# Performance work log

Measured on AMD Instinct MI355X. Metric: run time of the kernel, lower is better.

Reference implementation:

```python
"""Hybrid autoregressive decoder trunk: DEPTH post-norm (DeepNorm) layers.
Each layer, with alpha = (2*DEPTH)^(1/4):
  x <- LN1(alpha*x + 0.5*SwiGLU_1(x))                         (macaron half-step FFN)
  p  = x @ W_in   (one combined projection, columns partitioned among head groups)
  x <- LN2(alpha*x + concat[RWKV7(p_A), MultiScalePool(p_B), NSA(p_C)] @ W_out)
  x <- LN3(alpha*x + 0.5*SwiGLU_2(x))                         (macaron half-step FFN)
All token mixers are causal. Input x: (BATCH, SEQ, D_MODEL) float32.
Output: (BATCH, SEQ, D_MODEL).
"""
import numpy as np
import jax
import jax.numpy as jnp
from jax import lax

D_MODEL = 2048
BATCH = 4
SEQ = 4096
DEPTH = 4

F32 = jnp.float32
HEAD_DIM = 64
D_MIX = D_MODEL
D_RWKV = (3 * D_MIX) // 8
D_POOL = D_MIX // 4
D_NSA = D_MIX - D_RWKV - D_POOL
RW_HEADS = D_RWKV // HEAD_DIM
RW_DECAY_LORA = 64
RW_A_LORA = 64
RW_GATE_LORA = 128
RW_GN_EPS = 64e-5
RW_COLS = 3 * D_RWKV + RW_DECAY_LORA + RW_A_LORA + RW_GATE_LORA
RW_SPLITS = (D_RWKV, 2 * D_RWKV, 3 * D_RWKV, 3 * D_RWKV + RW_DECAY_LORA,
             3 * D_RWKV + RW_DECAY_LORA + RW_A_LORA)
POOL_WINDOWS = (2, 4, 8, 16)
POOL_GROUP = D_POOL // 4
NSA_HEADS = D_NSA // HEAD_DIM
NSA_KV_HEADS = 3
NSA_GQA = NSA_HEADS // NSA_KV_HEADS
NSA_KV = NSA_KV_HEADS * HEAD_DIM
NSA_COLS = D_NSA + 6 * NSA_KV + 3 * NSA_HEADS
NSA_SPLITS = (D_NSA, D_NSA + NSA_KV, D_NSA + 2 * NSA_KV, D_NSA + 3 * NSA_KV,
              D_NSA + 4 * NSA_KV, D_NSA + 5 * NSA_KV, D_NSA + 6 * NSA_KV)
CMP_BLOCK = 32
CMP_STRIDE = 16
CMP_HIDDEN = 256
SEL_BLOCK = 64
SEL_TOPK = 16
FORCE_SCORE = 1e9
WINDOW = 512
Q_BLOCK = 128
SEL_Q_CHUNK = 64
ROPE_THETA = 500000.0
ROPE_DIM = HEAD_DIM // 4
D_FF = ((8 * D_MODEL // 3 + 127) // 128) * 128
IN_COLS = RW_COLS + D_POOL + NSA_COLS
ALPHA = (2 * DEPTH) ** 0.25
BETA = (8 * DEPTH) ** -0.25
LN_EPS = 1e-5


def layer_norm(x, g, b):
    xf = x.astype(F32)
    mu = xf.mean(-1, keepdims=True)
    var = jnp.square(xf - mu).mean(-1, keepdims=True)
    return ((xf - mu) * lax.rsqrt(var + LN_EPS) * g + b).astype(x.dtype)


def swiglu(x, w_up, w_down):
    a, b = jnp.split(x @ w_up, 2, axis=-1)
    return (jax.nn.silu(a) * b) @ w_down


def token_shift(t):
    return jnp.pad(t[:, :-1], ((0, 0), (1, 0), (0, 0)))


def partial_rope(x, pos):
    half = ROPE_DIM // 2
    inv_freq = ROPE_THETA ** (-jnp.arange(half, dtype=F32) / half)
    ang = pos.astype(F32)[:, None] * inv_freq
    cos, sin = jnp.cos(ang)[:, None, :], jnp.sin(ang)[:, None, :]
    x1, x2, xp = x[..., :half], x[..., half:ROPE_DIM], x[..., ROPE_DIM:]
    rot = jnp.concatenate([x1 * cos - x2 * sin, x2 * cos + x1 * sin], axis=-1)
    return jnp.concatenate([rot.astype(x.dtype), xp], axis=-1)


def masked_softmax(s, mask):
    s = jnp.where(mask, s.astype(F32), -jnp.inf)
    m = jnp.max(s, axis=-1, keepdims=True)
    m = jnp.where(jnp.isfinite(m), m, 0.0)
    e = jnp.where(mask, jnp.exp(s - m), 0.0)
    return e / jnp.maximum(e.sum(-1, keepdims=True), jnp.finfo(F32).tiny)


def rwkv7_mix(p, mu, w0, w2, a0, a2, g2, k_k, k_a, r_k, gn_g, gn_b):
    """RWKV-7 time mixing. p: (B, S, RW_COLS) -> (B, S, D_RWKV)."""
    B, S, _ = p.shape
    dt = p.dtype
    p = p + (token_shift(p) - p) * mu
    r, k, v, wl, al, gl = jnp.split(p, RW_SPLITS, axis=-1)
    w = -jax.nn.softplus(-(w0 + jnp.tanh(wl) @ w2).astype(F32)) - 0.5
    decay = jnp.exp(-jnp.exp(w))
    a = jax.nn.sigmoid((a0 + al @ a2).astype(F32))
    g = jax.nn.sigmoid(gl) @ g2

    def heads(t):
        return t.astype(F32).reshape(B, S, RW_HEADS, HEAD_DIM)

    kk = heads(k * k_k)
    kk = kk / jnp.maximum(jnp.linalg.norm(kk, axis=-1, keepdims=True), 1e-12)
    k_mod = k.astype(F32) * (1.0 + (a - 1.0) * k_a)
    r_h, k_h, v_h, w_h, a_h = heads(r), heads(k_mod), heads(v), heads(decay), heads(a)

    def step(state, inp):
        r_t, w_t, k_t, v_t, kk_t, a_t = inp
        sa = jnp.einsum('bhvk,bhk->bhv', state, kk_t)
        state = (state * w_t[:, :, None, :]
                 - sa[..., None] * (kk_t * a_t)[:, :, None, :]
                 + v_t[..., :, None] * k_t[..., None, :])
        return state, jnp.einsum('bhvk,bhk->bhv', state, r_t)

    xs = tuple(jnp.moveaxis(t, 1, 0) for t in (r_h, w_h, k_h, v_h, kk, a_h))
    state0 = jnp.zeros((B, RW_HEADS, HEAD_DIM, HEAD_DIM), F32)
    _, y = lax.scan(step, state0, xs)
    y = jnp.moveaxis(y, 0, 1)
    ym = y.mean(-1, keepdims=True)
    yv = jnp.square(y - ym).mean(-1, keepdims=True)
    y = ((y - ym) * lax.rsqrt(yv + RW_GN_EPS)).reshape(B, S, D_RWKV) * gn_g + gn_b
    bonus = (jnp.sum(r_h * k_h * r_k, axis=-1, keepdims=True) * v_h).reshape(B, S, D_RWKV)
    return ((y + bonus) * g).astype(dt)


def pool_mix(p, pool_w, pool_b, pool_scale):
    """Causal multi-scale pooling. p: (B, S, D_POOL) -> (B, S, D_POOL)."""
    B, S, _ = p.shape
    n_g = len(POOL_WINDOWS)
    pf = p.astype(F32).reshape(B, S, n_g, POOL_GROUP)
    cs = jnp.cumsum(pf, axis=1)
    t1 = jnp.arange(1, S + 1, dtype=F32)
    pooled = []
    for gi, win in enumerate(POOL_WINDOWS):
        c = cs[:, :, gi]
        lagged = jnp.pad(c, ((0, 0), (win, 0), (0, 0)))[:, :S]
        count = jnp.minimum(t1, float(win))[None, :, None]
        pooled.append((c - lagged) / count - pf[:, :, gi])
    z = jnp.stack(pooled, axis=2)
    z = jnp.einsum('bsgc,gcd->bsgd', z, pool_w) + pool_b.reshape(n_g, POOL_GROUP)
    z = z * pool_scale.reshape(n_g, POOL_GROUP)
    return z.reshape(B, S, D_POOL).astype(p.dtype)


def compress(blocks, pe, w1, w2):
    h = jnp.einsum('bnlhd,ldf->bnhf', blocks + pe[:, None, :], w1)
    return jax.nn.gelu(h) @ w2


def nsa_mix(p, pos, cmp_pe_k, cmp_pe_v, cmp_k_w1, cmp_k_w2, cmp_v_w1, cmp_v_w2, gate_b):
    """Native sparse attention. p: (B, S, NSA_COLS) -> (B, S, D_NSA)."""
    B, S, _ = p.shape
    dt = p.dtype
    q, kc, vc, ks, vs, kw, vw, gl = jnp.split(p, NSA_SPLITS, axis=-1)
    kv_shape = (B, S, NSA_KV_HEADS, HEAD_DIM)
    q = partial_rope(q.reshape(B, S, NSA_HEADS, HEAD_DIM), pos)
    q = q.reshape(B, S, NSA_KV_HEADS, NSA_GQA, HEAD_DIM) * (HEAD_DIM ** -0.5)
    kc, vc, vs, vw = (t.reshape(kv_shape) for t in (kc, vc, vs, vw))
    ks = partial_rope(ks.reshape(kv_shape), pos)
    kw = partial_rope(kw.reshape(kv_shape), pos)
    gates = jax.nn.sigmoid((gl + gate_b).astype(F32)).reshape(B, S, NSA_KV_HEADS, NSA_GQA, 3)

    n_cmp = (S - CMP_BLOCK) // CMP_STRIDE + 1
    cmp_start = np.arange(n_cmp) * CMP_STRIDE
    cmp_idx = cmp_start[:, None] + np.arange(CMP_BLOCK)[None, :]
    cmp_end = cmp_start + CMP_BLOCK - 1
    k_cmp = compress(kc[:, cmp_idx], cmp_pe_k, cmp_k_w1, cmp_k_w2)
    v_cmp = compress(vc[:, cmp_idx], cmp_pe_v, cmp_v_w1, cmp_v_w2)
    k_cmp = partial_rope(k_cmp, jnp.asarray(cmp_end))
    s_cmp = jnp.einsum('bshgd,bnhd->bshgn', q, k_cmp)
    mask_cmp = (jnp.asarray(cmp_end)[None, :] <= pos[:, None])[None, :, None, None, :]
    p_cmp = masked_softmax(s_cmp, mask_cmp)
    o_cmp = jnp.einsum('bshgn,bnhd->bshgd', p_cmp.astype(dt), v_cmp)

    n_sel = S // SEL_BLOCK
    k_sel = min(SEL_TOPK, n_sel)
    sel_start = np.arange(n_sel) * SEL_BLOCK
    overlap = np.clip(np.minimum(cmp_start[:, None] + CMP_BLOCK, sel_start[None, :] + SEL_BLOCK)
                      - np.maximum(cmp_start[:, None], sel_start[None, :]), 0, None) / CMP_BLOCK
    imp = jnp.einsum('bshgn,nj->bshj', p_cmp, jnp.asarray(overlap, F32))
    blk = jnp.arange(n_sel)[None, :]
    cur = (pos // SEL_BLOCK)[:, None]
    forced = (blk == 0) | (blk == cur) | (blk == cur - 1)
    score = jnp.where(forced[None, :, None, :], FORCE_SCORE, imp)
    score = jnp.where((blk <= cur)[None, :, None, :], score, -jnp.inf)
    top_val, top_idx = lax.top_k(score, k_sel)
    top_ok = top_val > -jnp.inf
    ks_blk = ks.reshape(B, n_sel, SEL_BLOCK, NSA_KV_HEADS, HEAD_DIM).transpose(0, 3, 1, 2, 4)
    vs_blk = vs.reshape(B, n_sel, SEL_BLOCK, NSA_KV_HEADS, HEAD_DIM).transpose(0, 3, 1, 2, 4)
    nc = S // SEL_Q_CHUNK
    b_ix = jnp.arange(B)[:, None, None, None]
    h_ix = jnp.arange(NSA_KV_HEADS)[None, None, :, None]
    tok = jnp.arange(SEL_BLOCK)

    def chunk_first(t):
        return jnp.moveaxis(t.reshape(B, nc, SEL_Q_CHUNK, *t.shape[2:]), 1, 0)

    def sel_chunk(args):
        qc, idx, ok, qpos = args
        kg = ks_blk[b_ix, h_ix, idx]
        vg = vs_blk[b_ix, h_ix, idx]
        kpos = idx[..., None] * SEL_BLOCK + tok
        mask = ok[..., None] & (kpos <= qpos[None, :, None, None, None])
        s = jnp.einsum('bchgd,bchkld->bchgkl', qc, kg)
        pr = masked_softmax(s.reshape(*s.shape[:4], -1), mask.reshape(*mask.shape[:3], 1, -1))
        return jnp.einsum('bchgn,bchnd->bchgd', pr.astype(dt),
                          vg.reshape(*vg.shape[:3], -1, HEAD_DIM))

    o_sel = lax.map(sel_chunk, (chunk_first(q), chunk_first(top_idx), chunk_first(top_ok),
                                pos.reshape(nc, SEL_Q_CHUNK)))
    o_sel = jnp.moveaxis(o_sel, 0, 1).reshape(B, S, NSA_KV_HEADS, NSA_GQA, HEAD_DIM)

    n_qb = S // Q_BLOCK
    span = WINDOW + Q_BLOCK
    win_idx = np.arange(n_qb)[:, None] * Q_BLOCK + np.arange(span)[None, :]
    pad = ((0, 0), (WINDOW, 0), (0, 0), (0, 0))
    kb = jnp.pad(kw, pad)[:, win_idx]
    vb = jnp.pad(vw, pad)[:, win_idx]
    kpos = (win_idx - WINDOW)[:, None, :]
    qpos = np.arange(S).reshape(n_qb, Q_BLOCK)[:, :, None]
    mask_w = (kpos >= 0) & (kpos <= qpos) & (kpos > qpos - WINDOW)
    qb = q.reshape(B, n_qb, Q_BLOCK, NSA_KV_HEADS, NSA_GQA, HEAD_DIM)
    s_w = jnp.einsum('bnqhgd,bnkhd->bnhgqk', qb, kb)
    p_w = masked_softmax(s_w, jnp.asarray(mask_w)[None, :, None, None])
    o_win = jnp.einsum('bnhgqk,bnkhd->bnqhgd', p_w.astype(dt), vb)
    o_win = o_win.reshape(B, S, NSA_KV_HEADS, NSA_GQA, HEAD_DIM)

    o = gates[..., 0:1] * o_cmp + gates[..., 1:2] * o_sel + gates[..., 2:3] * o_win
    return o.reshape(B, S, D_NSA).astype(dt)


def setup_inputs(seed: int = 0) -> dict:
    key = jax.random.key(seed)
    keys = iter(jax.random.split(key, 48))
    L = DEPTH

    def nrm(shape, scale):
        return scale * jax.random.normal(next(keys), shape, F32)

    def unif(shape, lo, hi):
        return jax.random.uniform(next(keys), shape, F32, lo, hi)

    return {
        "x": nrm((BATCH, SEQ, D_MODEL), 1.0),
        "ffn1_w_up": nrm((L, D_MODEL, 2 * D_FF), D_MODEL ** -0.5),
        "ffn1_w_down": nrm((L, D_FF, D_MODEL), BETA * D_FF ** -0.5),
        "ln1_g": 1.0 + nrm((L, D_MODEL), 0.02),
        "ln1_b": nrm((L, D_MODEL), 0.02),
        "w_in": nrm((L, D_MODEL, IN_COLS), D_MODEL ** -0.5),
        "rw_mu": unif((L, RW_COLS), 0.0, 1.0),
        "rw_w0": unif((L, D_RWKV), -6.0, -1.0),
        "rw_w2": nrm((L, RW_DECAY_LORA, D_RWKV), RW_DECAY_LORA ** -0.5),
        "rw_a0": nrm((L, D_RWKV), 0.1),
        "rw_a2": nrm((L, RW_A_LORA, D_RWKV), RW_A_LORA ** -0.5),
        "rw_g2": nrm((L, RW_GATE_LORA, D_RWKV), RW_GATE_LORA ** -0.5),
        "rw_k_k": 0.85 + nrm((L, D_RWKV), 0.02),
        "rw_k_a": 1.0 + nrm((L, D_RWKV), 0.02),
        "rw_r_k": nrm((L, RW_HEADS, HEAD_DIM), 0.1),
        "rw_gn_g": 1.0 + nrm((L, D_RWKV), 0.02),
        "rw_gn_b": nrm((L, D_RWKV), 0.02),
        "pool_w": nrm((L, len(POOL_WINDOWS), POOL_GROUP, POOL_GROUP), POOL_GROUP ** -0.5),
        "pool_b": nrm((L, D_POOL), 0.02),
        "pool_scale": 1.0 + nrm((L, D_POOL), 0.1),
        "nsa_cmp_pe_k": nrm((L, CMP_BLOCK, HEAD_DIM), 0.02),
        "nsa_cmp_pe_v": nrm((L, CMP_BLOCK, HEAD_DIM), 0.02),
        "nsa_cmp_k_w1": nrm((L, CMP_BLOCK, HEAD_DIM, CMP_HIDDEN), (CMP_BLOCK * HEAD_DIM) ** -0.5),
        "nsa_cmp_k_w2": nrm((L, CMP_HIDDEN, HEAD_DIM), CMP_HIDDEN ** -0.5),
        "nsa_cmp_v_w1": nrm((L, CMP_BLOCK, HEAD_DIM, CMP_HIDDEN), (CMP_BLOCK * HEAD_DIM) ** -0.5),
        "nsa_cmp_v_w2": nrm((L, CMP_HIDDEN, HEAD_DIM), CMP_HIDDEN ** -0.5),
        "nsa_gate_b": nrm((L, 3 * NSA_HEADS), 0.1),
        "w_out": nrm((L, D_MIX, D_MODEL), BETA * D_MIX ** -0.5),
        "ln2_g": 1.0 + nrm((L, D_MODEL), 0.02),
        "ln2_b": nrm((L, D_MODEL), 0.02),
        "ffn2_w_up": nrm((L, D_MODEL, 2 * D_FF), D_MODEL ** -0.5),
        "ffn2_w_down": nrm((L, D_FF, D_MODEL), BETA * D_FF ** -0.5),
        "ln3_g": 1.0 + nrm((L, D_MODEL), 0.02),
        "ln3_b": nrm((L, D_MODEL), 0.02),
    }


def reference(x, ffn1_w_up, ffn1_w_down, ln1_g, ln1_b, w_in, rw_mu, rw_w0, rw_w2, rw_a0,
              rw_a2, rw_g2, rw_k_k, rw_k_a, rw_r_k, rw_gn_g, rw_gn_b, pool_w, pool_b,
              pool_scale, nsa_cmp_pe_k, nsa_cmp_pe_v, nsa_cmp_k_w1, nsa_cmp_k_w2,
              nsa_cmp_v_w1, nsa_cmp_v_w2, nsa_gate_b, w_out, ln2_g, ln2_b, ffn2_w_up,
              ffn2_w_down, ln3_g, ln3_b):
    pos = jnp.arange(x.shape[1])
    for l in range(DEPTH):
        x = layer_norm(ALPHA * x + 0.5 * swiglu(x, ffn1_w_up[l], ffn1_w_down[l]), ln1_g[l], ln1_b[l])
        p = x @ w_in[l]
        p_rw, p_pool, p_nsa = jnp.split(p, (RW_COLS, RW_COLS + D_POOL), axis=-1)
        y_rw = rwkv7_mix(p_rw, rw_mu[l], rw_w0[l], rw_w2[l], rw_a0[l], rw_a2[l], rw_g2[l],
                         rw_k_k[l], rw_k_a[l], rw_r_k[l], rw_gn_g[l], rw_gn_b[l])
        y_pool = pool_mix(p_pool, pool_w[l], pool_b[l], pool_scale[l])
        y_nsa = nsa_mix(p_nsa, pos, nsa_cmp_pe_k[l], nsa_cmp_pe_v[l], nsa_cmp_k_w1[l],
                        nsa_cmp_k_w2[l], nsa_cmp_v_w1[l], nsa_cmp_v_w2[l], nsa_gate_b[l])
        y = jnp.concatenate([y_rw, y_pool, y_nsa], axis=-1) @ w_out[l]
        x = layer_norm(ALPHA * x + y, ln2_g[l], ln2_b[l])
        x = layer_norm(ALPHA * x + 0.5 * swiglu(x, ffn2_w_up[l], ffn2_w_down[l]), ln3_g[l], ln3_b[l])
    return x
```

## Files before the change

### kernel.hip

```cpp
#include <hip/hip_runtime.h>
#include <cstdio>
#include <cstdint>
namespace pg8 {
#define PG8_LAS __attribute__((address_space(3)))
typedef unsigned short bf16_t;
typedef short bf16x8 __attribute__((ext_vector_type(8)));
typedef float f32x4 __attribute__((ext_vector_type(4)));
typedef unsigned u32x4 __attribute__((ext_vector_type(4)));
constexpr int BM = 256, BK = 64, HALF = 128, HTB = HALF * BK * 2  , STAGE_BYTES = 8 * HTB, NXCD = 8, WGM = 8;

__host__ __device__ __forceinline__ int lds_byte(int r, int c) { const int st = (r >> 4) * 2 + (c >> 5), rr = r & 15, cc = c & 31, ob = rr * 64 + cc * 2; return st * 1024 + (ob ^ (((ob >> 9) & 1) << 5)); }
__host__ __device__ __forceinline__ void stage_rc(int b, int& R, int& C) { const int st = b / 1024, sb = b % 1024, swz = sb ^ (((sb >> 9) & 1) << 5); R = (st >> 1) * 16 + swz / 64; C = (st & 1) * 32 + (swz % 64) / 2; }
__host__ __device__ __forceinline__ int perm32(int rho) { const int n = rho >> 4, i = rho & 15; return 8 * (i >> 2) + 4 * n + (i & 3); }

struct Unit { int pm, pn; };
struct Gemm { const bf16_t* A; const bf16_t* Bt; int M, N, K; };

struct StaticOrder {
    int nM, nN, nwg, G, c;
    __host__ __device__ void init(int M, int N, int G_, int c_) { nM = M / BM; nN = N / BM; nwg = nM * nN; G = G_; c = c_; }
    __host__ __device__ bool next(int i, Unit& u) const {
        const long L = (long)i * G + c; if (L >= nwg) return false;
        int wgid = (int)L; { const int q = nwg / NXCD, r = nwg % NXCD, xcd = wgid % NXCD, off = wgid / NXCD; wgid = (xcd < r ? xcd * (q + 1) : r * (q + 1) + (xcd - r) * q) + off; }
        const int nig = WGM * nN, gid = wgid / nig, fm = gid * WGM, gsz = (nM - fm) < WGM ? (nM - fm) : WGM;
        u.pm = fm + ((wgid % nig) % gsz); u.pn = (wgid % nig) / gsz; return true;
    }
    __device__ __forceinline__ void a_ready(const Unit&) const {}
    __device__ __forceinline__ void done(const Unit&) const {}
};

__device__ __forceinline__ unsigned cvt_pk_bf16(float lo, float hi) { unsigned r; asm volatile("v_cvt_pk_bf16_f32 %0, %1, %2" : "=v"(r) : "v"(lo), "v"(hi)); return r; }
typedef float f32x2 __attribute__((ext_vector_type(2)));
struct EpiSwiGLU {
    static constexpr bool PERM = true, AFTER_DRAIN = false;
    bf16_t* H; int ldh;
    __device__ __forceinline__ void operator()(const f32x4 (&acc)[2][2][4][2], const Unit& u, int wr, int wc, int fr, int fq) const {
        const int row0 = u.pm * BM + wr * 64 + fr, col0 = u.pn * HALF + wc * 32 + 8 * fq;
#pragma unroll
        for (int ai = 0; ai < 2; ++ai)
#pragma unroll
            for (int m = 0; m < 4; ++m) { bf16_t* rowp = H + (size_t)(row0 + ai * HALF + m * 16) * ldh + col0;
                float hv[8];
#pragma unroll
                for (int n = 0; n < 2; ++n)
#pragma unroll
                    for (int i = 0; i < 4; ++i) { const float a = acc[ai][0][m][n][i], b = acc[ai][1][m][n][i];
                        const float e = __builtin_amdgcn_exp2f(a * -1.44269504089f); hv[n * 4 + i] = a * __builtin_amdgcn_rcpf(1.0f + e) * b; }
                u32x4 w; w.x = cvt_pk_bf16(hv[0], hv[1]); w.y = cvt_pk_bf16(hv[2], hv[3]); w.z = cvt_pk_bf16(hv[4], hv[5]); w.w = cvt_pk_bf16(hv[6], hv[7]);
                *(u32x4*)rowp = w; }
    }
};
struct EpiResid {
    static constexpr bool PERM = false, AFTER_DRAIN = false;
    const float* X; float* Y; int ldc; float alpha, s; int ln;
    __device__ __forceinline__ void operator()(const f32x4 (&acc)[2][2][4][2], const Unit& u, int wr, int wc, int fr, int fq) const {
        const int row0 = u.pm * BM + wr * 64 + fr, col0 = u.pn * BM + wc * 32 + 4 * fq;
#pragma unroll
        for (int ai = 0; ai < 2; ++ai)
#pragma unroll
            for (int m = 0; m < 4; ++m) { const int row = row0 + ai * HALF + m * 16; const size_t off = (size_t)row * ldc + col0;
                const float* stats = Y + (size_t)16384 * 2048; const float* lng = stats + 2 * 16384; const float* lnb = lng + 2048;
                f32x2 st = {0.f, 1.f}; if (ln) st = *(const f32x2*)(stats + 2 * (size_t)row);
#pragma unroll
                for (int bj = 0; bj < 2; ++bj)
#pragma unroll
                    for (int n = 0; n < 2; ++n) { f32x4 xv = *(const f32x4*)(X + off + bj * HALF + n * 16);
                        if (ln) { const f32x4 gv = *(const f32x4*)(lng + col0 + bj * HALF + n * 16), bv = *(const f32x4*)(lnb + col0 + bj * HALF + n * 16); xv = (xv - st.x) * st.y * gv + bv; }
                        *(f32x4*)(Y + off + bj * HALF + n * 16) = xv * alpha + acc[ai][bj][m][n] * s; }
                asm volatile("" ::: "memory"); }
    }
};
struct EpiF32 {
    static constexpr bool PERM = false, AFTER_DRAIN = false;
    float* C; int ldc;
    __device__ __forceinline__ void operator()(const f32x4 (&acc)[2][2][4][2], const Unit& u, int wr, int wc, int fr, int fq) const {
        const int row0 = u.pm * BM + wr * 64 + fr, col0 = u.pn * BM + wc * 32 + 4 * fq;
#pragma unroll
        for (int ai = 0; ai < 2; ++ai)
#pragma unroll
            for (int m = 0; m < 4; ++m) { float* rowp = C + (size_t)(row0 + ai * HALF + m * 16) * ldc + col0;
#pragma unroll
                for (int bj = 0; bj < 2; ++bj)
#pragma unroll
                    for (int n = 0; n < 2; ++n) *(f32x4*)(rowp + bj * HALF + n * 16) = acc[ai][bj][m][n]; }
    }
};

template <class Epi, class Sched, bool ALIGN_EPI = false, bool SP2 = false>
__device__ __forceinline__ void gemm_phase(PG8_LAS unsigned char* lds, const Gemm g, const Sched& S, const Epi& E) {
    int tid_ = threadIdx.x; asm volatile("" : "+v"(tid_));
    const int tid = tid_, wid = __builtin_amdgcn_readfirstlane(tid >> 6), lane = tid & 63, wr = wid >> 2, wc = wid & 3, fr = lane & 15, fq = lane >> 4;
    const int K = g.K, nt = K / BK;
    unsigned voffA[2], voffB[2];
#pragma unroll
    for (int i = 0; i < 2; ++i) { int R, C; stage_rc(tid * 16 + i * 8192, R, C); const int Rb = Epi::PERM ? ((R & ~31) + perm32(R & 31)) : R;
        voffA[i] = (unsigned)(R * K + C) * 2u; voffB[i] = (unsigned)(Rb * K + C) * 2u; }
    const size_t kstep = (size_t)(BK * 2);
    const size_t hstep = (size_t)HALF * K * 2;
    const size_t tstep = 2 * hstep;
    const unsigned ldsw = (unsigned)wid * 1024u;
    const int aoff = lds_byte(wr * 64 + fr, fq * 8), boff = lds_byte(wc * 32 + fr, fq * 8);
#define PG8_SA(b, h) (((b) * 2 + (h)) * HTB)
#define PG8_SB(b, h) ((4 + (b) * 2 + (h)) * HTB)
#define PG8_STAGE(bufoff, gbase, voff) do { _Pragma("unroll") for (int _i = 0; _i < 2; ++_i) \
        __builtin_amdgcn_global_load_lds((const unsigned*)((const char*)(gbase) + (voff)[_i]), (PG8_LAS unsigned*)(lds + (bufoff) + ldsw + _i * 8192), 16, 0, 0); } while (0)
#define PG8_LDA(dst, b, h) do { _Pragma("unroll") for (int m = 0; m < 4; ++m) _Pragma("unroll") for (int k = 0; k < 2; ++k) dst[m][k] = *(const PG8_LAS bf16x8*)(lds + PG8_SA(b, h) + aoff + m * 2048 + k * 1024); } while (0)
#define PG8_LDB(dst, b, h) do { _Pragma("unroll") for (int n = 0; n < 2; ++n) _Pragma("unroll") for (int k = 0; k < 2; ++k) dst[n][k] = *(const PG8_LAS bf16x8*)(lds + PG8_SB(b, h) + boff + n * 2048 + k * 1024); } while (0)
#define PG8_MMA(ai, bj, At, Bt) do { __builtin_amdgcn_s_setprio(1); _Pragma("unroll") for (int m = 0; m < 4; ++m) _Pragma("unroll") for (int n = 0; n < 2; ++n) _Pragma("unroll") for (int k = 0; k < 2; ++k) \
        acc[ai][bj][m][n] = __builtin_amdgcn_mfma_f32_16x16x32_bf16(Bt[n][k], At[m][k], acc[ai][bj][m][n], 0, 0, 0); __builtin_amdgcn_s_setprio(0); } while (0)
#define PG8_WAIT_V(n) asm volatile("s_waitcnt vmcnt(" #n ")" ::: "memory")
#define PG8_WAIT_L(n) asm volatile("s_waitcnt lgkmcnt(" #n ")" ::: "memory")
#define PG8_BAR __builtin_amdgcn_s_barrier()
#define PG8_SCHED __builtin_amdgcn_sched_barrier(0)
    Unit cur, nxt; int ui = 0;
    if (!S.next(0, cur)) return;
    f32x4 acc[2][2][4][2];
#pragma unroll
    for (int a = 0; a < 2; ++a)
#pragma unroll
        for (int b = 0; b < 2; ++b)
#pragma unroll
            for (int m = 0; m < 4; ++m)
#pragma unroll
                for (int n = 0; n < 2; ++n) acc[a][b][m][n] = (f32x4){0.f, 0.f, 0.f, 0.f};
    bf16x8 At[4][2], B0[2][2], B1[2][2];
    const char* cA = (const char*)g.A + (size_t)cur.pm * tstep; const char* cB = (const char*)g.Bt + (size_t)cur.pn * tstep;
    S.a_ready(cur);
    if constexpr (SP2) {
        PG8_STAGE(PG8_SB(0, 0), cB, voffB); PG8_STAGE(PG8_SB(0, 1), cB + hstep, voffB); PG8_STAGE(PG8_SA(0, 0), cA, voffA); PG8_STAGE(PG8_SA(0, 1), cA + hstep, voffA);
        if (wr == 1) PG8_BAR;
        PG8_WAIT_V(2); PG8_BAR;
        PG8_STAGE(PG8_SB(1, 0), cB + kstep, voffB); PG8_STAGE(PG8_SA(1, 0), cA + kstep, voffA); PG8_STAGE(PG8_SB(1, 1), cB + hstep + kstep, voffB);
        PG8_WAIT_V(6); PG8_BAR;
    } else {
        PG8_STAGE(PG8_SB(0, 0), cB, voffB); PG8_STAGE(PG8_SA(0, 0), cA, voffA); PG8_STAGE(PG8_SB(0, 1), cB + hstep, voffB); PG8_STAGE(PG8_SA(0, 1), cA + hstep, voffA);
        if (wr == 1) PG8_BAR;
        PG8_WAIT_V(4); PG8_BAR;
        PG8_STAGE(PG8_SB(1, 0), cB + kstep, voffB); PG8_STAGE(PG8_SA(1, 0), cA + kstep, voffA); PG8_STAGE(PG8_SB(1, 1), cB + hstep + kstep, voffB);
        PG8_WAIT_V(6); PG8_BAR;
    }
    for (;;) {
        const bool has_next = S.next(ui + 1, nxt);
        const char* nA = has_next ? (const char*)g.A + (size_t)nxt.pm * tstep : cA; const char* nB = has_next ? (const char*)g.Bt + (size_t)nxt.pn * tstep : cB;
        for (int t = 0; t < nt; t += 2) {
            const bool last = (t == nt - 2);
            const char* a1 = cA + (size_t)(t + 1) * kstep;
            const char* a2 = last ? nA : cA + (size_t)(t + 2) * kstep; const char* b2 = last ? nB : cB + (size_t)(t + 2) * kstep;
            const char* a3 = a2 + kstep; const char* b3 = b2 + kstep;
            if (last && has_next) S.a_ready(nxt);
            if constexpr (SP2) {
            PG8_LDB(B0, 0, 0); PG8_LDB(B1, 0, 1); PG8_SCHED; PG8_LDA(At, 0, 0); PG8_STAGE(PG8_SA(1, 1), a1 + hstep, voffA);
            PG8_WAIT_V(8); PG8_WAIT_L(0); PG8_BAR; PG8_MMA(0, 0, At, B0); PG8_MMA(0, 1, At, B1); PG8_BAR; PG8_SCHED;
            PG8_LDA(At, 0, 1); PG8_STAGE(PG8_SB(0, 0), b2, voffB); PG8_STAGE(PG8_SB(0, 1), b2 + hstep, voffB); PG8_STAGE(PG8_SA(0, 0), a2, voffA);
            PG8_WAIT_V(8); PG8_WAIT_L(0); PG8_BAR; PG8_MMA(1, 0, At, B0); PG8_MMA(1, 1, At, B1); PG8_BAR; PG8_SCHED;
            PG8_LDB(B0, 1, 0); PG8_LDB(B1, 1, 1); PG8_SCHED; PG8_LDA(At, 1, 0); PG8_STAGE(PG8_SA(0, 1), a2 + hstep, voffA);
            PG8_WAIT_V(8); PG8_WAIT_L(0); PG8_BAR; PG8_MMA(0, 0, At, B0); PG8_MMA(0, 1, At, B1); PG8_BAR; PG8_SCHED;
            PG8_LDA(At, 1, 1); PG8_STAGE(PG8_SB(1, 0), b3, voffB); PG8_STAGE(PG8_SB(1, 1), b3 + hstep, voffB); PG8_STAGE(PG8_SA(1, 0), a3, voffA);
            PG8_WAIT_V(8); PG8_WAIT_L(0); PG8_BAR; PG8_MMA(1, 0, At, B0); PG8_MMA(1, 1, At, B1); PG8_BAR; PG8_SCHED;
            } else {
            PG8_LDB(B0, 0, 0); PG8_SCHED; PG8_LDA(At, 0, 0); PG8_STAGE(PG8_SA(1, 1), a1 + hstep, voffA);
            PG8_WAIT_L(8); PG8_BAR; PG8_WAIT_L(0); PG8_MMA(0, 0, At, B0); PG8_BAR; PG8_SCHED;
            PG8_LDB(B1, 0, 1); PG8_STAGE(PG8_SB(0, 0), b2, voffB);
            PG8_BAR; PG8_WAIT_L(0); PG8_MMA(0, 1, At, B1); PG8_BAR;
            PG8_LDA(At, 0, 1); PG8_STAGE(PG8_SA(0, 0), a2, voffA);
            PG8_BAR; PG8_WAIT_L(0); PG8_MMA(1, 0, At, B0); PG8_BAR; PG8_SCHED;
            PG8_STAGE(PG8_SB(0, 1), b2 + hstep, voffB);
            PG8_WAIT_V(6); PG8_BAR; PG8_MMA(1, 1, At, B1); PG8_BAR;
            PG8_LDB(B0, 1, 0); PG8_SCHED; PG8_LDA(At, 1, 0); PG8_STAGE(PG8_SA(0, 1), a2 + hstep, voffA);
            PG8_WAIT_L(8); PG8_BAR; PG8_WAIT_L(0); PG8_MMA(0, 0, At, B0); PG8_BAR; PG8_SCHED;
            PG8_LDB(B1, 1, 1); PG8_STAGE(PG8_SB(1, 0), b3, voffB);
            PG8_BAR; PG8_WAIT_L(0); PG8_MMA(0, 1, At, B1); PG8_BAR;
            PG8_LDA(At, 1, 1); PG8_STAGE(PG8_SA(1, 0), a3, voffA);
            PG8_BAR; PG8_WAIT_L(0); PG8_MMA(1, 0, At, B0); PG8_BAR; PG8_SCHED;
            PG8_STAGE(PG8_SB(1, 1), b3 + hstep, voffB);
            PG8_WAIT_V(6); PG8_BAR; PG8_MMA(1, 1, At, B1); PG8_BAR;
            }
        }
        if constexpr (ALIGN_EPI) { if (wr == 0) PG8_BAR; }
        if constexpr (!Epi::AFTER_DRAIN) { E(acc, cur, wr, wc, fr, fq); S.done(cur); }
        if (!has_next) break;
#pragma unroll
        for (int a = 0; a < 2; ++a)
#pragma unroll
            for (int b = 0; b < 2; ++b)
#pragma unroll
                for (int m = 0; m < 4; ++m)
#pragma unroll
                    for (int n = 0; n < 2; ++n) acc[a][b][m][n] = (f32x4){0.f, 0.f, 0.f, 0.f};
        cur = nxt; cA = nA; cB = nB; ++ui;
        if constexpr (ALIGN_EPI) { if (wr == 1) PG8_BAR; }
    }
    PG8_WAIT_V(0);
    if constexpr (!ALIGN_EPI) { if (wr == 0) PG8_BAR; }
    PG8_BAR;
    if constexpr (Epi::AFTER_DRAIN) { E.fused(acc, cur, wr, wc, fr, fq, lds, wid, lane); S.done(cur); }
#undef PG8_SA
#undef PG8_SB
#undef PG8_STAGE
#undef PG8_LDA
#undef PG8_LDB
#undef PG8_MMA
#undef PG8_WAIT_V
#undef PG8_WAIT_L
#undef PG8_BAR
#undef PG8_SCHED
}
}

constexpr int NWAVES = 8, NTHR = 512;
constexpr int NB = 4, SEQ = 4096, DM = 2048, MTOK = NB * SEQ, NLAYER = 4;
constexpr int DFF = 5504, NUP = 2 * DFF;
constexpr int INC = 5028, INP = 5120;
constexpr int DRW = 768, RWC = 2560, PO_POOL = 2560, DPOOL = 512, PO_NSA = 3072;
constexpr int PO_Q = PO_NSA, PO_KC = PO_NSA + 768, PO_VC = PO_KC + 192, PO_KS = PO_VC + 192, PO_VS = PO_KS + 192, PO_KW = PO_VS + 192, PO_VW = PO_KW + 192, PO_GL = PO_VW + 192;
static_assert(PO_GL + 36 == INC, "W_in column map");
constexpr int NCMP = 255, NCMPP = 256;
constexpr float ALPHA = 1.6817928305074290f;
constexpr float LN_EPS = 1e-5f, GN_EPS = 64e-5f;
constexpr int NPH = 1 + 14 * NLAYER;

constexpr size_t MiB = 1u << 20;
constexpr size_t WS_CTL = 0, CTL_ZERO_BYTES = 1 * MiB;
constexpr size_t WS_ROPE = 1 * MiB;
constexpr size_t WS_KC = 2 * MiB, WS_VC = 2 * MiB + 512 * 1024;
constexpr size_t WS_SC = 3 * MiB;
constexpr size_t WS_WUP1 = 8 * MiB, WS_WDN1 = 51 * MiB, WS_WIN = WS_WDN1 + 21 * MiB + 512 * 1024, WS_WOUT = WS_WIN + 20 * MiB, WS_WUP2 = WS_WOUT + 8 * MiB, WS_WDN2 = WS_WUP2 + 43 * MiB;
constexpr size_t WS_XB = 165 * MiB;
static_assert(WS_WDN2 + (size_t)DM * DFF * 2 <= WS_XB, "weights map");
constexpr size_t WS_CAT = 229 * MiB;
constexpr size_t WS_QR = 293 * MiB;
constexpr size_t WS_KS = 317 * MiB, WS_KW = 323 * MiB, WS_VS = 329 * MiB, WS_VW = 335 * MiB;
constexpr size_t WS_P = 341 * MiB;
constexpr size_t WS_H = 661 * MiB;
constexpr size_t WS_Y = 833 * MiB;
constexpr size_t WS_SV = WS_H;
constexpr size_t SV_STRIDE = 48 * MiB;
static_assert(WS_SV + 6 * SV_STRIDE <= WS_Y + 128 * MiB, "scan overlay");
constexpr size_t WS_G = 961 * MiB, WS_YS = 1009 * MiB;
constexpr size_t WS_VST = 1057 * MiB, WS_VWT = 1063 * MiB;
constexpr size_t WS_VCT = 6 * MiB;
constexpr size_t WS_SW = 1069 * MiB;
constexpr size_t WS_W2T = WS_SW, WS_A2T = WS_W2T + 768 * 64 * 2, WS_G2T = WS_A2T + 768 * 64 * 2, WS_PWT = WS_G2T + 768 * 128 * 2;
constexpr size_t WS_W1T = WS_PWT + 4 * 128 * 128 * 2, WS_W2CT = WS_W1T + 2 * 256 * 2048 * 2, WS_CBIAS = WS_W2CT + 2 * 64 * 256 * 2;
constexpr size_t WS_SPREC = 1073 * MiB;
constexpr size_t SPREC_BYTES = 15360, WS_YR = WS_SPREC + (size_t)NB * 12 * 256 * SPREC_BYTES + MiB;
constexpr size_t WS_STATS = WS_YR + 128 * MiB;
constexpr size_t WS_END = WS_STATS + MiB;
static_assert(WS_CBIAS + 2 * 256 * 4 <= WS_END, "small weights map");

constexpr int LDS_SCRATCH = 147456;
constexpr int LDS_BYTES = LDS_SCRATCH + 1024, MISC_OFF = LDS_SCRATCH + 320;

#define GAS __attribute__((address_space(1)))
#define LAS __attribute__((address_space(3)))
typedef unsigned short bf16;
typedef float f32x4 __attribute__((ext_vector_type(4)));
typedef float f32x2 __attribute__((ext_vector_type(2)));
typedef unsigned u32x4 __attribute__((ext_vector_type(4)));
typedef unsigned u32x2 __attribute__((ext_vector_type(2)));
#define LDS_WAIT() asm volatile("s_waitcnt lgkmcnt(0)" ::: "memory")
__device__ __forceinline__ unsigned f2bf(float f) { unsigned u = __builtin_bit_cast(unsigned, f); return (u + 0x7fffu + ((u >> 16) & 1u)) >> 16; }
__device__ __forceinline__ unsigned pk2(float lo, float hi) { return f2bf(lo) | (f2bf(hi) << 16); }
__device__ __forceinline__ float bf2f(unsigned short b) { return __builtin_bit_cast(float, ((unsigned)b) << 16); }
__device__ __forceinline__ float wave_sum(float v) {
#pragma unroll
    for (int o = 1; o < 64; o <<= 1) v += __shfl_xor(v, o);
    return v;
}
__device__ __forceinline__ float wave_max(float v) {
#pragma unroll
    for (int o = 1; o < 64; o <<= 1) v = fmaxf(v, __shfl_xor(v, o));
    return v;
}
__device__ __forceinline__ float sigmoidf_(float x) { return 1.0f / (1.0f + expf(-x)); }
template <int CTRL> __device__ __forceinline__ float dpp_f(float v) { return __builtin_bit_cast(float, __builtin_amdgcn_update_dpp(0, __builtin_bit_cast(int, v), CTRL, 0xF, 0xF, true)); }
__device__ __forceinline__ float row16_sum(float v) {
    v += dpp_f<0xB1>(v); v += dpp_f<0x4E>(v); v += dpp_f<0x141>(v); v += dpp_f<0x140>(v); return v;
}

#define XB_TMO      128
#define XB_XCNT(j)  (256  + 64 * (j))
#define XB_XSUB(j)  (1280 + 64 * (j))
#define XB_XGEN(j)  (2304 + 64 * (j))
#define XB_TOP      3328
#define XB_TOPGEN   3392
#define XCD_BAR_WORDS 3456
#define XB_SPIN_CAP (1u << 18)

__device__ __forceinline__ unsigned xb_ld(unsigned* p)              { return __hip_atomic_load(p, __ATOMIC_RELAXED, __HIP_MEMORY_SCOPE_AGENT); }
__device__ __forceinline__ unsigned xb_add(unsigned* p, unsigned v) { return __hip_atomic_fetch_add(p, v, __ATOMIC_RELAXED, __HIP_MEMORY_SCOPE_AGENT); }
__device__ __forceinline__ unsigned xb_xcc_id() { return (unsigned)__builtin_amdgcn_s_getreg((3 << 11) | 20) & 0xFu; }
#define XB_SPIN(cond, bar) do { unsigned _sp = 0; while (cond) { __builtin_amdgcn_s_sleep(1); \
    if ((++_sp & 255u) == 0u) { if (xb_ld(&(bar)[XB_TMO])) break; if (_sp > XB_SPIN_CAP) { atomicAdd(&(bar)[XB_TMO], 1u); break; } } } } while (0)

struct XcdBarrier {
    unsigned* bar; unsigned x;
    volatile LAS unsigned* st;
};

__device__ __forceinline__ XcdBarrier xcd_barrier_post(unsigned* bar, volatile LAS unsigned* st) {
    XcdBarrier b; b.bar = bar; b.x = xb_xcc_id(); b.st = st;
    if (threadIdx.x == 0) (void)xb_add(&bar[XB_XCNT(b.x)], 1u);
    return b;
}
__device__ __forceinline__ void xcd_barrier_complete(unsigned* bar, unsigned x, unsigned& nloc, unsigned& nx) {
    const unsigned G = gridDim.x * gridDim.y * gridDim.z;
    unsigned sum, cnt, mine, sp = 0u;
    for (;;) {
        sum = 0u; cnt = 0u; mine = 0u;
#pragma unroll
        for (unsigned j = 0; j < 16; ++j) { const unsigned c = xb_ld(&bar[XB_XCNT(j)]); sum += c; cnt += (c > 0u) ? 1u : 0u; mine = (j == x) ? c : mine; }
        if (sum == G) break;
        __builtin_amdgcn_s_sleep(1);
        if ((++sp & 255u) == 0u) { if (xb_ld(&bar[XB_TMO])) break; if (sp > XB_SPIN_CAP) { atomicAdd(&bar[XB_TMO], 1u); break; } }
    }
    nloc = mine > 0u ? mine : 1u; nx = cnt > 0u ? cnt : 1u;
}

__device__ __forceinline__ void xcd_barrier(const XcdBarrier& b) {
    asm volatile("s_waitcnt vmcnt(0)" ::: "memory");
    __syncthreads();
    if (threadIdx.x == 0) {
        unsigned* bar = b.bar;
        __builtin_amdgcn_s_waitcnt(0);
        unsigned nloc = b.st[0], nx = b.st[1];
        if (nloc == 0u) { xcd_barrier_complete(bar, b.x, nloc, nx); b.st[0] = nloc; b.st[1] = nx; }
        const unsigned old = xb_add(&bar[XB_XSUB(b.x)], 1u);
        const unsigned gen = old / nloc;
        if (old + 1u == (gen + 1u) * nloc) {
            __builtin_amdgcn_fence(__ATOMIC_RELEASE, "agent");
            asm volatile("s_waitcnt vmcnt(0)" ::: "memory");
            const unsigned og = xb_add(&bar[XB_TOP], 1u);
            const unsigned tg = og / nx;
            if (og + 1u == (tg + 1u) * nx) xb_add(&bar[XB_TOPGEN], 1u);
            else XB_SPIN(xb_ld(&bar[XB_TOPGEN]) == tg, bar);
            __builtin_amdgcn_fence(__ATOMIC_ACQUIRE, "agent");
            xb_add(&bar[XB_XGEN(b.x)], 1u);
            asm volatile("s_waitcnt vmcnt(0)" ::: "memory");
        } else {
            XB_SPIN(xb_ld(&bar[XB_XGEN(b.x)]) == gen, bar);
            __builtin_amdgcn_fence(__ATOMIC_ACQUIRE, "agent");
            asm volatile("s_waitcnt vmcnt(0)" ::: "memory");
        }
    }
    __syncthreads();
}

struct Args { const float* in[34]; float* out; unsigned char* ws; int ph_lo, ph_hi; };
__device__ __forceinline__ int opaque0() { int z = 0; asm volatile("" : "+s"(z)); return z; }
#define OPQ_S(x) asm volatile("" : "+s"(x))
#define OPQ_SI(x) do { (x) = __builtin_amdgcn_readfirstlane(x); asm volatile("" : "+s"(x)); } while (0)
#define OPQ_V(x) asm volatile("" : "+v"(x))
#define INPTR(a, idx) ((a).in[(idx) + opaque0()])
enum { I_X = 0, I_UP1, I_DN1, I_LN1G, I_LN1B, I_WIN, I_MU, I_W0, I_W2, I_A0, I_A2, I_G2, I_KK, I_KA, I_RK, I_GNG, I_GNB, I_PW, I_PB, I_PS, I_PEK, I_PEV, I_CK1, I_CK2, I_CV1, I_CV2, I_GB, I_WOUT, I_LN2G, I_LN2B, I_UP2, I_DN2, I_LN3G, I_LN3B };

__device__ __forceinline__ void transpose_item(const float* W, int K, int Nsrc, bf16* WT, int dst0, LAS float* scr, int k0, int n0, int lane) {
    const int c4 = lane & 15, rq = lane >> 4; const int n = n0 + 4 * c4; const bool ok = n < Nsrc;
    const float* wp = W + (size_t)(k0 + rq) * Nsrc + n;
#pragma unroll 8
    for (int i = 0; i < 16; ++i) { const f32x4 v = ok ? *(const f32x4*)(wp + (size_t)(4 * i) * Nsrc) : (f32x4){0.f, 0.f, 0.f, 0.f}; LAS float* d = scr + (4 * i + rq) * 65 + 4 * c4; d[0] = v.x; d[1] = v.y; d[2] = v.z; d[3] = v.w; }
    LDS_WAIT();
    const int c = lane & 7;
#pragma unroll
    for (int j = 0; j < 8; ++j) { const int nn = (lane >> 3) + 8 * j; const LAS float* s = scr + (8 * c) * 65 + nn;
        u32x4 o; o.x = pk2(s[0 * 65], s[1 * 65]); o.y = pk2(s[2 * 65], s[3 * 65]); o.z = pk2(s[4 * 65], s[5 * 65]); o.w = pk2(s[6 * 65], s[7 * 65]);
        *(u32x4*)(WT + (size_t)(dst0 + nn) * K + k0 + 8 * c) = o; }
    LDS_WAIT();
}
__device__ __forceinline__ int up_dst_row(int n0) { return n0 < DFF ? 256 * (n0 / 128) + (n0 % 128) : 256 * ((n0 - DFF) / 128) + 128 + ((n0 - DFF) % 128); }

__device__ __forceinline__ void phase_wconv(const Args& a, int l, LAS unsigned char* lds, int gw, int NGW, int wave, int lane) {
    OPQ_SI(gw); OPQ_SI(wave); OPQ_V(lane);
    LAS float* scr = (LAS float*)(lds + wave * 16640);
    unsigned char* ws = a.ws + opaque0();
    constexpr int I_UP = (DM / 64) * (NUP / 64), I_DN = (DFF / 64) * (DM / 64), I_IN = (DM / 64) * (INP / 64), I_OUT = (DM / 64) * (DM / 64);
    constexpr int NIT = 2 * I_UP + 2 * I_DN + I_IN + I_OUT + 12 + 12 + 24 + 16 + 256 + 8;
    for (int it = gw; it < NIT; it += NGW) {
        int r = it;
        if (r < 2 * I_UP) { const int which = r / I_UP; r -= which * I_UP; const int nblk = NUP / 64, kb = r / nblk, nb = r % nblk;
            const float* W = a.in[which ? I_UP2 : I_UP1] + (size_t)l * DM * NUP; bf16* WT = (bf16*)(ws + (which ? WS_WUP2 : WS_WUP1));
            transpose_item(W, DM, NUP, WT, up_dst_row(64 * nb), scr, 64 * kb, 64 * nb, lane); continue; }
        r -= 2 * I_UP;
        if (r < 2 * I_DN) { const int which = r / I_DN; r -= which * I_DN; const int nblk = DM / 64, kb = r / nblk, nb = r % nblk;
            const float* W = a.in[which ? I_DN2 : I_DN1] + (size_t)l * DFF * DM; bf16* WT = (bf16*)(ws + (which ? WS_WDN2 : WS_WDN1));
            transpose_item(W, DFF, DM, WT, 64 * nb, scr, 64 * kb, 64 * nb, lane); continue; }
        r -= 2 * I_DN;
        if (r < I_IN) { const int nblk = INP / 64, kb = r / nblk, nb = r % nblk;
            transpose_item(INPTR(a, I_WIN) + (size_t)l * DM * INC, DM, INC, (bf16*)(ws + WS_WIN), 64 * nb, scr, 64 * kb, 64 * nb, lane); continue; }
        r -= I_IN;
        if (r < I_OUT) { const int nblk = DM / 64, kb = r / nblk, nb = r % nblk;
            transpose_item(INPTR(a, I_WOUT) + (size_t)l * DM * DM, DM, DM, (bf16*)(ws + WS_WOUT), 64 * nb, scr, 64 * kb, 64 * nb, lane); continue; }
        r -= I_OUT;
        if (r < 12) { transpose_item(INPTR(a, I_W2) + (size_t)l * 64 * DRW, 64, DRW, (bf16*)(ws + WS_W2T), 64 * r, scr, 0, 64 * r, lane); continue; } r -= 12;
        if (r < 12) { transpose_item(INPTR(a, I_A2) + (size_t)l * 64 * DRW, 64, DRW, (bf16*)(ws + WS_A2T), 64 * r, scr, 0, 64 * r, lane); continue; } r -= 12;
        if (r < 24) { const int kb = r / 12, nb = r % 12; transpose_item(INPTR(a, I_G2) + (size_t)l * 128 * DRW, 128, DRW, (bf16*)(ws + WS_G2T), 64 * nb, scr, 64 * kb, 64 * nb, lane); continue; } r -= 24;
        if (r < 16) { const int gi = r >> 2, q = r & 3, kb = q >> 1, nb = q & 1; transpose_item(INPTR(a, I_PW) + ((size_t)l * 4 + gi) * 128 * 128, 128, 128, (bf16*)(ws + WS_PWT) + gi * 128 * 128, 64 * nb, scr, 64 * kb, 64 * nb, lane); continue; } r -= 16;
        if (r < 256) { const int ten = r >> 7, q = r & 127, kb = q >> 2, nb = q & 3; transpose_item(INPTR(a, ten ? I_CV1 : I_CK1) + (size_t)l * 2048 * 256, 2048, 256, (bf16*)(ws + WS_W1T) + (size_t)ten * 256 * 2048, 64 * nb, scr, 64 * kb, 64 * nb, lane); continue; } r -= 256;
        { const int ten = r >> 2, kb = r & 3; transpose_item(INPTR(a, ten ? I_CV2 : I_CK2) + (size_t)l * 256 * 64, 256, 64, (bf16*)(ws + WS_W2CT) + (size_t)ten * 64 * 256, 0, scr, 64 * kb, 0, lane); }
    }
}

__device__ __forceinline__ void phase_prologue(const Args& a, int gtid, int NGT) {
    OPQ_V(gtid);
    const f32x4* x4 = (const f32x4*)INPTR(a, I_X); u32x2* xb = (u32x2*)(a.ws + WS_XB);
    for (size_t i = gtid; i < (size_t)MTOK * DM / 4; i += NGT) { const f32x4 v = x4[i]; u32x2 o; o.x = pk2(v.x, v.y); o.y = pk2(v.z, v.w); xb[i] = o; }
    f32x2* rope = (f32x2*)(a.ws + WS_ROPE);
    for (int i = gtid; i < SEQ * 8; i += NGT) { const int s = i >> 3, k = i & 7;
        const float inv = powf(500000.0f, -(float)k * 0.125f); const float ang = (float)s * inv;
        const double ad = (double)ang; const double q = __builtin_rint(ad * 0.15915494309189535); const double rr = ad - q * 6.283185307179586;
        const float rf = (float)rr; rope[i] = (f32x2){cosf(rf), sinf(rf)}; }
}

__device__ __forceinline__ void phase_ln(const float* Y, const float* g, const float* b, float* X, bf16* XB, float* stats, int gw, int NGW, int lane) {
    OPQ_SI(gw); OPQ_V(lane);
    f32x4 gv[8], bv[8];
#pragma unroll
    for (int j = 0; j < 8; ++j) { gv[j] = ((const f32x4*)g)[64 * j + lane]; bv[j] = ((const f32x4*)b)[64 * j + lane]; }
    if (gw < NWAVES) { f32x4* gd = (f32x4*)(stats + 2 * MTOK) + gw * 64 + lane; gd[0] = ((const f32x4*)g)[gw * 64 + lane]; gd[512] = ((const f32x4*)b)[gw * 64 + lane]; }
    for (int m = gw; m < MTOK; m += NGW) {
        const f32x4* yr = (const f32x4*)(Y + (size_t)m * DM) + lane; f32x4 v[8]; float s = 0.f;
#pragma unroll
        for (int j = 0; j < 8; ++j) { v[j] = yr[64 * j]; s += (v[j].x + v[j].y) + (v[j].z + v[j].w); }
        const float mean = wave_sum(s) * (1.f / DM); float s2 = 0.f;
#pragma unroll
        for (int j = 0; j < 8; ++j) { v[j] = v[j] - mean; s2 += (v[j].x * v[j].x + v[j].y * v[j].y) + (v[j].z * v[j].z + v[j].w * v[j].w); }
        const float rstd = 1.f / sqrtf(wave_sum(s2) * (1.f / DM) + LN_EPS);
        if (lane == 0) *(f32x2*)(stats + 2 * (size_t)m) = (f32x2){mean, rstd};
        u32x2* xb = (u32x2*)(XB + (size_t)m * DM) + lane;
        if (X) { f32x4* xr = (f32x4*)(X + (size_t)m * DM) + lane;
#pragma unroll
            for (int j = 0; j < 8; ++j) { const f32x4 o = v[j] * rstd * gv[j] + bv[j]; xr[64 * j] = o; } }
#pragma unroll
        for (int j = 0; j < 8; ++j) { const f32x4 o = v[j] * rstd * gv[j] + bv[j]; u32x2 w; w.x = pk2(o.x, o.y); w.y = pk2(o.z, o.w); xb[64 * j] = w; }
    }
}


typedef float f32x16 __attribute__((ext_vector_type(16)));
typedef short bf16x8 __attribute__((ext_vector_type(8)));
#define MFMA32(a, b, c) __builtin_amdgcn_mfma_f32_32x32x16_bf16((a), (b), (c), 0, 0, 0)
#define WSYNC() asm volatile("s_waitcnt lgkmcnt(0)" ::: "memory")
__device__ __forceinline__ void half_swap(float x, float& lo, float& hi) { float a = x, b = x; asm volatile("s_nop 1\n\tv_permlane32_swap_b32 %0, %1" : "+v"(a), "+v"(b)); lo = a; hi = b; }
__device__ __forceinline__ float half_max(float x) { float lo, hi; half_swap(x, lo, hi); return fmaxf(lo, hi); }
__device__ __forceinline__ float half_sum(float x) { float lo, hi; half_swap(x, lo, hi); return lo + hi; }
__device__ __forceinline__ float other_half(float x, int h) { float lo, hi; half_swap(x, lo, hi); return h ? lo : hi; }
__device__ __forceinline__ unsigned cvtpk(float lo, float hi) { unsigned r; asm volatile("v_cvt_pk_bf16_f32 %0, %1, %2" : "=v"(r) : "v"(lo), "v"(hi)); return r; }
__device__ __forceinline__ float half32_sum(float v) { v = row16_sum(v); float a = v, b = v; asm volatile("s_nop 1\n\tv_permlane16_swap_b32 %0, %1" : "+v"(a), "+v"(b)); return a + b; }
__device__ __forceinline__ int vt_pos(int k) { return 16 * ((k >> 2) & 1) + 8 * (k >> 4) + 4 * ((k >> 3) & 1) + (k & 3); }

#ifndef M1_PREFETCH
#define M1_PREFETCH 1
#endif
constexpr int XP = 264, ZP = 520, HP = 264;
__device__ __forceinline__ bf16x8 lds_frag(const LAS bf16* p) { return *(const LAS bf16x8*)p; }
__device__ __forceinline__ bf16x8 cvt8(const f32x4 a, const f32x4 b) { u32x4 w; w.x = cvtpk(a.x, a.y); w.y = cvtpk(a.z, a.w); w.z = cvtpk(b.x, b.y); w.w = cvtpk(b.z, b.w); return __builtin_bit_cast(bf16x8, w); }
__device__ __forceinline__ void phase_m1(const Args& a, int l, LAS unsigned char* lds, int bid, int G, int tid, int wave, int lane) {
    OPQ_SI(bid); OPQ_V(tid); OPQ_SI(wave); lane = tid & 63;
    unsigned char* ws = a.ws + opaque0(); const float* P = (const float*)(ws + WS_P);
    const int r = lane & 31, h = lane >> 5;
    const f32x2* rope = (const f32x2*)(ws + WS_ROPE);
    for (int unit = bid; unit < MTOK / 64; unit += G) {
        const int t0 = unit * 64, b = t0 >> 12, s0 = t0 & (SEQ - 1);
        LAS bf16* XL = (LAS bf16*)lds;
        LAS bf16* ZL = (LAS bf16*)(lds + 64 * XP * 2);
        { const float* mu = INPTR(a, I_MU) + (size_t)l * RWC;
            for (int i = tid; i < 64 * 256; i += NTHR) { const int tt = i >> 8, j = i & 255, col = 2304 + j; const int m = t0 + tt;
                const float pc = P[(size_t)m * INP + col]; const float pp = (s0 + tt) > 0 ? P[(size_t)(m - 1) * INP + col] : 0.f; const float v = pc + (pp - pc) * mu[col];
                const float f = j < 64 ? tanhf(v) : (j < 128 ? v : sigmoidf_(v)); XL[tt * XP + j] = (bf16)f2bf(f); }
            {
                const int ch = tid, gi = ch >> 7, win = 2 << gi; const float* pp = P + (size_t)t0 * INP + PO_POOL + ch; float sum = 0.f;
                for (int j = 1; j < win; ++j) if (s0 - j >= 0) sum += pp[-(ptrdiff_t)j * INP];
#pragma unroll 8
                for (int tt = 0; tt < 64; ++tt) { const int s = s0 + tt; const float cur = pp[(size_t)tt * INP]; sum += cur; const int cnt = (s + 1) < win ? (s + 1) : win;
                    ZL[tt * ZP + ch] = (bf16)f2bf(sum / (float)cnt - cur); if (s - win + 1 >= 0) sum -= pp[((ptrdiff_t)tt - win + 1) * INP]; } } }
        __syncthreads();
        {
            const float* mu = INPTR(a, I_MU) + (size_t)l * RWC; const float* w0 = INPTR(a, I_W0) + (size_t)l * DRW; const float* a0 = INPTR(a, I_A0) + (size_t)l * DRW;
            const float* k_k = INPTR(a, I_KK) + (size_t)l * DRW; const float* k_a = INPTR(a, I_KA) + (size_t)l * DRW; const float* r_k = INPTR(a, I_RK) + (size_t)l * DRW;
            const bf16* W2T = (const bf16*)(ws + WS_W2T); const bf16* A2T = (const bf16*)(ws + WS_A2T); const bf16* G2T = (const bf16*)(ws + WS_G2T);
            float* vKK = (float*)(ws + WS_SV); float* vWR = (float*)(ws + WS_SV + SV_STRIDE); float* vW = (float*)(ws + WS_SV + 2 * SV_STRIDE);
            float* vKM = (float*)(ws + WS_SV + 3 * SV_STRIDE); float* vBB = (float*)(ws + WS_SV + 4 * SV_STRIDE); float* vV = (float*)(ws + WS_SV + 5 * SV_STRIDE);
            float* vG = (float*)(ws + WS_G); float* SC = (float*)(ws + WS_SC);
#pragma unroll 1
            for (int jj = 0; jj < 3; ++jj) {
                const int job = wave + 8 * jj, hd = job >> 1, th = job & 1;
                f32x16 aU[2], aA[2];
#pragma unroll
                for (int t = 0; t < 2; ++t)
#pragma unroll
                    for (int i = 0; i < 16; ++i) { aU[t][i] = 0.f; aA[t][i] = 0.f; }
                const LAS bf16* xa = XL + (32 * th + r) * XP + 8 * h;
#pragma unroll
                for (int ks = 0; ks < 4; ++ks) { const bf16x8 xt = lds_frag(xa + 16 * ks), xl = lds_frag(xa + 64 + 16 * ks);
#pragma unroll
                    for (int t = 0; t < 2; ++t) { const int c = hd * 64 + 32 * t + r;
                        aU[t] = MFMA32(xt, *(const bf16x8*)(W2T + (size_t)c * 64 + 16 * ks + 8 * h), aU[t]);
                        aA[t] = MFMA32(xl, *(const bf16x8*)(A2T + (size_t)c * 64 + 16 * ks + 8 * h), aA[t]); } }
                float pmr[2], pmk[2], pmv[2], pw0[2], pa0[2], pkk[2], pka[2], prk[2];
#pragma unroll
                for (int t = 0; t < 2; ++t) { const int c = hd * 64 + 32 * t + r; pmr[t] = mu[c]; pmk[t] = mu[768 + c]; pmv[t] = mu[1536 + c]; pw0[t] = w0[c]; pa0[t] = a0[c]; pkk[t] = k_k[c]; pka[t] = k_a[c]; prk[t] = r_k[c]; }
                const int lo_p = 4 * h * INP + hd * 64 + r, lo_s = 4 * h * DRW + hd * 64 + r;
                float ld[2][12];
#define M1_LOADROW(buf, i) do { int mr_ = t0 + 32 * th + ((i) & 3) + 8 * ((i) >> 2); OPQ_SI(mr_); const bool first_ = (s0 + 32 * th + ((i) & 3) + 8 * ((i) >> 2) + 4 * h) == 0; \
        const float* pc_ = P + (size_t)mr_ * INP; const float* pp_ = pc_ - INP; _Pragma("unroll") for (int t = 0; t < 2; ++t) { const int o = lo_p + 32 * t; \
        buf[6 * t + 0] = pc_[o]; buf[6 * t + 1] = pc_[o + 768]; buf[6 * t + 2] = pc_[o + 1536]; buf[6 * t + 3] = first_ ? 0.f : pp_[o]; buf[6 * t + 4] = first_ ? 0.f : pp_[o + 768]; buf[6 * t + 5] = first_ ? 0.f : pp_[o + 1536]; } } while (0)
                M1_LOADROW(ld[0], 0);
#pragma unroll
                for (int i = 0; i < 16; ++i) {
#if M1_PREFETCH
                    if (i + 1 < 16) M1_LOADROW(ld[(i + 1) & 1], i + 1);
#else
                    if (i > 0) M1_LOADROW(ld[i & 1], i);
#endif
                    int mrow = t0 + 32 * th + (i & 3) + 8 * (i >> 2); OPQ_SI(mrow);
                    float rr[2], kv[2], vv[2], dec[2], av[2], kr[2], km[2];
                    float ss = 0.f, s1 = 0.f, s2 = 0.f, s3 = 0.f;
#pragma unroll
                    for (int t = 0; t < 2; ++t) { const float* L = ld[i & 1] + 6 * t;
                        const float rc = L[0], kc = L[1], vc = L[2], rp = L[3], kp = L[4], vp = L[5];
                        rr[t] = rc + (rp - rc) * pmr[t]; kv[t] = kc + (kp - kc) * pmk[t]; vv[t] = vc + (vp - vc) * pmv[t];
                        const float uu = pw0[t] + aU[t][i]; const float z = -uu; const float sp = z > 20.f ? z : log1pf(expf(z)); dec[t] = expf(-expf(-sp - 0.5f));
                        av[t] = sigmoidf_(pa0[t] + aA[t][i]);
                        kr[t] = kv[t] * pkk[t]; km[t] = kv[t] * (1.0f + (av[t] - 1.0f) * pka[t]);
                        ss += kr[t] * kr[t]; s1 += kr[t] * av[t] * rr[t]; s2 += km[t] * rr[t]; s3 += rr[t] * km[t] * prk[t]; }
                    ss = half32_sum(ss); s1 = half32_sum(s1); s2 = half32_sum(s2); s3 = half32_sum(s3);
                    const float invn = 1.0f / fmaxf(sqrtf(ss), 1e-12f);
                    const size_t ro = (size_t)mrow * DRW;
#pragma unroll
                    for (int t = 0; t < 2; ++t) { const int o = lo_s + 32 * t; const float kk = kr[t] * invn;
                        (vKK + ro)[o] = kk; (vWR + ro)[o] = dec[t] * rr[t]; (vW + ro)[o] = dec[t]; (vKM + ro)[o] = km[t]; (vBB + ro)[o] = kk * av[t]; (vV + ro)[o] = vv[t]; }
                    if (r == 0) *(f32x4*)(SC + ((size_t)mrow * 12 + hd) * 4 + 4 * h * 48) = (f32x4){s1 * invn, s2, s3, 0.f};
                    asm volatile("" ::: "memory");
                }
#undef M1_LOADROW
                { f32x16 aG[2];
#pragma unroll
                    for (int t = 0; t < 2; ++t)
#pragma unroll
                        for (int i = 0; i < 16; ++i) aG[t][i] = 0.f;
#pragma unroll
                    for (int ks = 0; ks < 8; ++ks) { const bf16x8 xg = lds_frag(xa + 128 + 16 * ks);
#pragma unroll
                        for (int t = 0; t < 2; ++t) { const int c = hd * 64 + 32 * t + r; aG[t] = MFMA32(xg, *(const bf16x8*)(G2T + (size_t)c * 128 + 16 * ks + 8 * h), aG[t]); } }
#pragma unroll
                    for (int i = 0; i < 16; ++i) { int mrow = t0 + 32 * th + (i & 3) + 8 * (i >> 2); OPQ_SI(mrow); float* gp = vG + (size_t)mrow * DRW;
#pragma unroll
                        for (int t = 0; t < 2; ++t) gp[lo_s + 32 * t] = aG[t][i]; } }
            }
        }
        {
            int lane_b = lane; OPQ_V(lane_b); const int r = lane_b & 31, h = lane_b >> 5;
            const int gi = wave >> 1, th = wave & 1; const bf16* PWT = (const bf16*)(ws + WS_PWT) + gi * 128 * 128;
            const float* pb = INPTR(a, I_PB) + (size_t)l * DPOOL + gi * 128; const float* psc = INPTR(a, I_PS) + (size_t)l * DPOOL + gi * 128; bf16* CAT = (bf16*)(ws + WS_CAT);
            f32x16 acc[4];
#pragma unroll
            for (int t = 0; t < 4; ++t)
#pragma unroll
                for (int i = 0; i < 16; ++i) acc[t][i] = 0.f;
            const LAS bf16* za = ZL + (32 * th + r) * ZP + gi * 128 + 8 * h;
#pragma unroll
            for (int ks = 0; ks < 8; ++ks) { const bf16x8 zf = lds_frag(za + 16 * ks);
#pragma unroll
                for (int t = 0; t < 4; ++t) acc[t] = MFMA32(zf, *(const bf16x8*)(PWT + (size_t)(32 * t + r) * 128 + 16 * ks + 8 * h), acc[t]); }
#pragma unroll
            for (int t = 0; t < 4; ++t) { const int d = 32 * t + r; const float bv = pb[d], sv = psc[d];
#pragma unroll
                for (int i = 0; i < 16; ++i) { const int m = t0 + 32 * th + (i & 3) + 8 * (i >> 2) + 4 * h; CAT[(size_t)m * DM + DRW + gi * 128 + d] = (bf16)f2bf((acc[t][i] + bv) * sv); } }
        }
        __syncthreads();
        {
            int tid_c = tid; OPQ_V(tid_c); const int tid = tid_c;
            bf16* QR = (bf16*)(ws + WS_QR); bf16* KS = (bf16*)(ws + WS_KS); bf16* KW = (bf16*)(ws + WS_KW); bf16* VST = (bf16*)(ws + WS_VST); bf16* VWT = (bf16*)(ws + WS_VWT);
            LAS float* T0 = (LAS float*)lds; LAS float* T1 = T0 + 64 * 193;
            for (int i = tid; i < 64 * 1152; i += NTHR) { const int tt = i / 1152, c = i - tt * 1152; const int m = t0 + tt, s = s0 + tt; const float* pr = P + (size_t)m * INP;
                int src; bf16* dst; float scale = 1.f;
                if (c < 768) { src = PO_Q + c; dst = QR + (size_t)m * 768 + c; scale = 0.125f * 1.4426950408889634f; }
                else if (c < 960) { const int cc = c - 768; src = PO_KS + cc; dst = KS + (((size_t)(b * 3 + (cc >> 6)) * 128 + (s >> 5)) * 32 + (s & 31)) * 64 + (cc & 63); }
                else { const int cc = c - 960; src = PO_KW + cc; dst = KW + (((size_t)(b * 3 + (cc >> 6)) * 128 + (s >> 5)) * 32 + (s & 31)) * 64 + (cc & 63); }
                const int d = c & 63; float v = pr[src];
                if (d < 16) { const f32x2 cs = rope[s * 8 + (d & 7)]; v = d < 8 ? v * cs.x - pr[src + 8] * cs.y : v * cs.x + pr[src - 8] * cs.y; }
                *dst = (bf16)f2bf(v * scale); }
            for (int i = tid; i < 64 * 384; i += NTHR) { const int tt = i / 384, c = i - tt * 384; const float* pr = P + (size_t)(t0 + tt) * INP;
                if (c < 192) T0[tt * 193 + c] = pr[PO_VS + c]; else T1[tt * 193 + (c - 192)] = pr[PO_VW + (c - 192)]; }
            __syncthreads();
            for (int i = tid; i < 384 * 64; i += NTHR) { const int c2 = i >> 6, tok = i & 63; const int which = c2 >= 192, c = which ? c2 - 192 : c2;
                const float v = (which ? T1 : T0)[tok * 193 + c]; const int sk = s0 + tok;
                bf16* dst = (which ? VWT : VST) + (((size_t)(b * 3 + (c >> 6)) * 128 + (sk >> 5)) * 64 + (c & 63)) * 32 + vt_pos(sk & 31); *dst = (bf16)f2bf(v); }
        }
        __syncthreads();
    }
    {
        int lane_d = lane; OPQ_V(lane_d); const int r = lane_d & 31, h = lane_d >> 5;
        LAS bf16* HL = (LAS bf16*)lds;
        bf16* KC = (bf16*)(ws + WS_KC); bf16* VCT = (bf16*)(ws + WS_VCT);
        for (int u = bid; u < 2 * NB * 3 * 8; u += G) {
            const int ten = u / 96, q = u - ten * 96, b = q / 24, q2 = q - b * 24, hh = q2 >> 3, nt = q2 & 7, n0 = 32 * nt;
            const bf16* W1T = (const bf16*)(ws + WS_W1T) + (size_t)ten * 256 * 2048 + (size_t)(32 * wave + r) * 2048 + 8 * h;
            const int tk0 = 16 * (n0 + r);
            const float* pa = P + ((size_t)b * SEQ + tk0) * INP + (ten ? PO_VC : PO_KC) + hh * 64 + 8 * h;
            const float* pep = INPTR(a, ten ? I_PEV : I_PEK) + (size_t)l * 2048 + 8 * h;
            f32x16 acc;
#pragma unroll
            for (int i = 0; i < 16; ++i) acc[i] = 0.f;
            f32x4 xa[2][8]; bf16x8 wb[2][4];
#define CMP_LOAD(sl, ll) do { const bool ok_ = tk0 + (ll) < SEQ; const float* pl_ = pa + (size_t)(ll) * INP; const float* pe_ = pep + 64 * (ll); _Pragma("unroll") for (int ds = 0; ds < 4; ++ds) { \
        xa[sl][2 * ds] = (ok_ ? *(const f32x4*)(pl_ + 16 * ds) : (f32x4){0.f, 0.f, 0.f, 0.f}) + *(const f32x4*)(pe_ + 16 * ds); xa[sl][2 * ds + 1] = (ok_ ? *(const f32x4*)(pl_ + 16 * ds + 4) : (f32x4){0.f, 0.f, 0.f, 0.f}) + *(const f32x4*)(pe_ + 16 * ds + 4); \
        wb[sl][ds] = *(const bf16x8*)(W1T + 64 * (ll) + 16 * ds); } } while (0)
            CMP_LOAD(0, 0);
#pragma unroll 1
            for (int ll = 0; ll < 32; ll += 2) {
                CMP_LOAD(1, ll + 1);
#pragma unroll
                for (int ds = 0; ds < 4; ++ds) acc = MFMA32(cvt8(xa[0][2 * ds], xa[0][2 * ds + 1]), wb[0][ds], acc);
                if (ll + 2 < 32) CMP_LOAD(0, ll + 2);
#pragma unroll
                for (int ds = 0; ds < 4; ++ds) acc = MFMA32(cvt8(xa[1][2 * ds], xa[1][2 * ds + 1]), wb[1][ds], acc);
            }
#undef CMP_LOAD
            {
#pragma unroll
                for (int i = 0; i < 16; ++i) { const float x = acc[i]; const float gl = 0.5f * x * (1.0f + tanhf(0.7978845608028654f * (x + 0.044715f * x * x * x)));
                    HL[((i & 3) + 8 * (i >> 2) + 4 * h) * HP + 32 * wave + r] = (bf16)f2bf(gl); } }
            __syncthreads();
            if (wave < 2) {
                const bf16* W2CT = (const bf16*)(ws + WS_W2CT) + (size_t)ten * 64 * 256 + (size_t)(32 * wave + r) * 256 + 8 * h;
                f32x16 o;
#pragma unroll
                for (int i = 0; i < 16; ++i) o[i] = 0.f;
                const LAS bf16* ha = HL + r * HP + 8 * h;
#pragma unroll
                for (int ks = 0; ks < 16; ++ks) o = MFMA32(lds_frag(ha + 16 * ks), *(const bf16x8*)(W2CT + 16 * ks), o);
                const int d = 32 * wave + r;
#pragma unroll
                for (int i = 0; i < 16; ++i) { const int n = n0 + (i & 3) + 8 * (i >> 2) + 4 * h; float v = o[i];
                    if (ten == 0) { const float other = dpp_f<0x128>(v);
                        if (wave == 0 && r < 16) { const f32x2 cs = rope[((16 * n + 31) & (SEQ - 1)) * 8 + (r & 7)]; v = r < 8 ? v * cs.x - other * cs.y : v * cs.x + other * cs.y; }
                        if (n < NCMP) KC[((size_t)(b * 3 + hh) * NCMPP + n) * 64 + d] = (bf16)f2bf(v); }
                    else if (n < NCMP) VCT[(((size_t)(b * 3 + hh) * 8 + (n >> 5)) * 64 + d) * 32 + vt_pos(n & 31)] = (bf16)f2bf(v); }
            }
            __syncthreads();
        }
    }
}

constexpr int SPX = 72;
__device__ __forceinline__ void phase_scan_prep(const Args& a, LAS unsigned char* lds, int gw, int NGW, int wave, int lane) {
    OPQ_SI(gw); OPQ_SI(wave); OPQ_V(lane);
    unsigned char* ws = a.ws + opaque0();
    LAS unsigned char* wl = lds + wave * 16384;
    LAS bf16* XA = (LAS bf16*)wl; LAS bf16* XR = XA + 16 * SPX; LAS bf16* XB_ = XR + 16 * SPX; LAS bf16* XK = XB_ + 16 * SPX;
    LAS float* GB = (LAS float*)(wl + 4 * 16 * SPX * 2); LAS float* GK = GB + 256; LAS float* HB = GK + 256; LAS float* HK = HB + 256; LAS float* NM = HK + 256;
    const int r = lane & 31, h = lane >> 5;
    const GAS float* vKK = (const GAS float*)(ws + WS_SV); const GAS float* vWR = (const GAS float*)(ws + WS_SV + SV_STRIDE); const GAS float* vW = (const GAS float*)(ws + WS_SV + 2 * SV_STRIDE);
    const GAS float* vKM = (const GAS float*)(ws + WS_SV + 3 * SV_STRIDE); const GAS float* vBB = (const GAS float*)(ws + WS_SV + 4 * SV_STRIDE); const GAS float* vV = (const GAS float*)(ws + WS_SV + 5 * SV_STRIDE);
#pragma unroll 1
    for (int item = gw; item < NB * 12 * 256; item += NGW) {
        const int hd = item >> 8, c = item & 255, b = hd / 12, hh = hd - b * 12;
        const size_t o0 = ((size_t)b * SEQ + 16 * c) * DRW + hh * 64 + lane;
        GAS unsigned char* rec = (GAS unsigned char*)(ws + WS_SPREC) + (size_t)item * SPREC_BYTES;
        float al[16], rh[16], be[16], ka[16], vv[16]; float g = 1.f;
#pragma unroll
        for (int t = 0; t < 16; ++t) { const size_t o = o0 + (size_t)t * DRW; const float w = vW[o], kk = vKK[o], bb = vBB[o], km = vKM[o], wr = vWR[o]; vv[t] = vV[o];
            al[t] = g * kk; rh[t] = g * wr; g *= w; const float ig = 1.0f / g; be[t] = bb * ig; ka[t] = km * ig; }
#pragma unroll
        for (int t = 0; t < 16; ++t) { XA[t * SPX + lane] = (bf16)f2bf(al[t]); XR[t * SPX + lane] = (bf16)f2bf(rh[t]); XB_[t * SPX + lane] = (bf16)f2bf(be[t]); XK[t * SPX + lane] = (bf16)f2bf(ka[t]); }
#pragma unroll
        for (int hp = 0; hp < 2; ++hp) {
            u32x4 wb, wk, wv;
            wb.x = cvtpk(be[4 * hp + 0], be[4 * hp + 1]); wb.y = cvtpk(be[4 * hp + 2], be[4 * hp + 3]); wb.z = cvtpk(be[8 + 4 * hp + 0], be[8 + 4 * hp + 1]); wb.w = cvtpk(be[8 + 4 * hp + 2], be[8 + 4 * hp + 3]);
            wk.x = cvtpk(ka[4 * hp + 0], ka[4 * hp + 1]); wk.y = cvtpk(ka[4 * hp + 2], ka[4 * hp + 3]); wk.z = cvtpk(ka[8 + 4 * hp + 0], ka[8 + 4 * hp + 1]); wk.w = cvtpk(ka[8 + 4 * hp + 2], ka[8 + 4 * hp + 3]);
            wv.x = cvtpk(vv[4 * hp + 0], vv[4 * hp + 1]); wv.y = cvtpk(vv[4 * hp + 2], vv[4 * hp + 3]); wv.z = cvtpk(vv[8 + 4 * hp + 0], vv[8 + 4 * hp + 1]); wv.w = cvtpk(vv[8 + 4 * hp + 2], vv[8 + 4 * hp + 3]);
            *(GAS u32x4*)(rec + 4096 + ((h * 2 + hp) * 32 + r) * 16) = wb; *(GAS u32x4*)(rec + 6144 + ((h * 2 + hp) * 32 + r) * 16) = wk;
            *(GAS u32x4*)(rec + 9216 + h * 3072 + 2048 + (hp * 32 + r) * 16) = wv; }
        *(GAS float*)(rec + 8704 + ((h * 2 + ((r >> 2) & 1)) * 16 + (r & 3) + 4 * (r >> 3)) * 4) = g;
        WSYNC();
        const bool lo16 = r < 16; const bf16x8 zf = {0, 0, 0, 0, 0, 0, 0, 0};
#define SP_GRAM(X1, X2, OUT, INCL) do { f32x16 D; _Pragma("unroll") for (int i = 0; i < 16; ++i) D[i] = 0.f; \
            _Pragma("unroll") for (int ks = 0; ks < 4; ++ks) { const bf16x8 fa = lo16 ? *(const LAS bf16x8*)(X1 + r * SPX + 16 * ks + 8 * h) : zf, fb = lo16 ? *(const LAS bf16x8*)(X2 + r * SPX + 16 * ks + 8 * h) : zf; D = MFMA32(fa, fb, D); } \
            if (lo16) { _Pragma("unroll") for (int i = 0; i < 8; ++i) { const int t = (i & 3) + 8 * (i >> 2) + 4 * h; OUT[t * 16 + r] = (INCL ? r <= t : r < t) ? D[i] : 0.f; } } } while (0)
        SP_GRAM(XA, XB_, GB, false); SP_GRAM(XA, XK, GK, false); SP_GRAM(XR, XB_, HB, true); SP_GRAM(XR, XK, HK, true);
#undef SP_GRAM
        WSYNC();
        { const int cc = lane & 15; float n[16];
#pragma unroll
            for (int t = 0; t < 16; ++t) { float acc = t == cc ? 1.f : 0.f;
#pragma unroll
                for (int s2 = 0; s2 < t; ++s2) acc -= GB[t * 16 + s2] * n[s2];
                n[t] = acc; }
            if (lane < 16) {
#pragma unroll
                for (int t = 0; t < 16; ++t) NM[t * 16 + cc] = n[t]; } }
        if (lo16) { u32x4 w_; const LAS float* hr = HB + r * 16 + 4 * h;
            w_.x = cvtpk(hr[0], hr[1]); w_.y = cvtpk(hr[2], hr[3]); w_.z = cvtpk(hr[8], hr[9]); w_.w = cvtpk(hr[10], hr[11]); *(GAS u32x4*)(rec + 8192 + (h * 16 + r) * 16) = w_; }
        WSYNC();
        { float ap[16];
#pragma unroll
            for (int t = 0; t < 16; ++t) { float acc = 0.f;
#pragma unroll
                for (int s2 = 0; s2 <= t; ++s2) acc = fmaf(NM[t * 16 + s2], al[s2], acc);
                ap[t] = acc; }
#pragma unroll
            for (int t = 0; t < 16; ++t) XA[t * SPX + lane] = (bf16)f2bf(ap[t]); }
        WSYNC();
        if (lo16) {
#pragma unroll
            for (int ks = 0; ks < 4; ++ks) { const LAS bf16* pa = XA + r * SPX + 16 * ks + 4 * h; const LAS bf16* pr = XR + r * SPX + 16 * ks + 4 * h;
                const u32x2 a0 = *(const LAS u32x2*)pa, a1 = *(const LAS u32x2*)(pa + 8), r0 = *(const LAS u32x2*)pr, r1 = *(const LAS u32x2*)(pr + 8);
                *(GAS u32x4*)(rec + ((ks * 2 + h) * 16 + r) * 16) = (u32x4){a0.x, a0.y, a1.x, a1.y}; *(GAS u32x4*)(rec + 2048 + ((ks * 2 + h) * 16 + r) * 16) = (u32x4){r0.x, r0.y, r1.x, r1.y}; } }
        { float wq[16], p1[16], yk[16];
#pragma unroll
            for (int t = 0; t < 16; ++t) { float acc = 0.f, acy = 0.f;
#pragma unroll
                for (int s2 = 0; s2 <= t; ++s2) { if (s2 < t) acc = fmaf(GK[t * 16 + s2], vv[s2], acc); acy = fmaf(HK[t * 16 + s2], vv[s2], acy); }
                wq[t] = acc; yk[t] = acy; }
#pragma unroll
            for (int t = 0; t < 16; ++t) { float acc = 0.f;
#pragma unroll
                for (int s2 = 0; s2 <= t; ++s2) acc = fmaf(NM[t * 16 + s2], wq[s2], acc);
                p1[t] = acc; }
            GAS unsigned char* rv = rec + 9216 + h * 3072;
#pragma unroll
            for (int hq = 0; hq < 2; ++hq) { u32x4 wp, wy;
                wp.x = cvtpk(p1[4 * hq + 0], p1[4 * hq + 1]); wp.y = cvtpk(p1[4 * hq + 2], p1[4 * hq + 3]); wp.z = cvtpk(p1[8 + 4 * hq + 0], p1[8 + 4 * hq + 1]); wp.w = cvtpk(p1[8 + 4 * hq + 2], p1[8 + 4 * hq + 3]);
                wy.x = cvtpk(yk[4 * hq + 0], yk[4 * hq + 1]); wy.y = cvtpk(yk[4 * hq + 2], yk[4 * hq + 3]); wy.z = cvtpk(yk[8 + 4 * hq + 0], yk[8 + 4 * hq + 1]); wy.w = cvtpk(yk[8 + 4 * hq + 2], yk[8 + 4 * hq + 3]);
                *(GAS u32x4*)(rv + (hq * 32 + r) * 16) = wp; *(GAS u32x4*)(rv + 1024 + (hq * 32 + r) * 16) = wy; } }
        WSYNC();
    }
}
__device__ __forceinline__ void scan_seq(const Args& a, LAS unsigned char* lds, int grp, int lane) {
    OPQ_SI(grp); OPQ_V(lane);
    __builtin_amdgcn_s_setprio(3);
    unsigned char* ws = a.ws + opaque0();
    const int hd = grp % 48, vt = grp / 48, b = hd / 12, hh = hd - b * 12;
    const int r = lane & 31, h = lane >> 5; const bool lo16 = r < 16;
    LAS unsigned char* RS = lds + 16384;
    const GAS unsigned char* recs = (const GAS unsigned char*)(ws + WS_SPREC) + (size_t)hd * 256 * SPREC_BYTES;
    GAS float* yp = (GAS float*)(ws + WS_YS) + (size_t)b * SEQ * DRW + hh * 64 + 32 * vt + r;
    const bf16x8 zf = {0, 0, 0, 0, 0, 0, 0, 0};
    f32x16 T0, T1;
#pragma unroll
    for (int i = 0; i < 16; ++i) { T0[i] = 0.f; T1[i] = 0.f; }
#define SQ_DMA(slot, ck) do { const GAS unsigned char* rp_ = recs + (size_t)(ck) * SPREC_BYTES + lane * 16; LAS unsigned char* ls_ = RS + (slot) * 12288; \
        _Pragma("unroll") for (int q = 0; q < 9; ++q) __builtin_amdgcn_global_load_lds((const unsigned*)(rp_ + 1024 * q), (LAS unsigned*)(ls_ + 1024 * q), 16, 0, 0); \
        _Pragma("unroll") for (int q = 0; q < 3; ++q) __builtin_amdgcn_global_load_lds((const unsigned*)(rp_ + 9216 + 3072 * vt + 1024 * q), (LAS unsigned*)(ls_ + 9216 + 1024 * q), 16, 0, 0); } while (0)
    SQ_DMA(0, 0); SQ_DMA(1, 1);
#pragma unroll 1
    for (int ck = 0; ck < 256; ++ck) {
        const LAS unsigned char* L = RS + (ck & 1) * 12288;
        if (ck == 0) asm volatile("s_waitcnt vmcnt(12)" ::: "memory"); else if (ck + 1 < 256) asm volatile("s_waitcnt vmcnt(20)" ::: "memory"); else asm volatile("s_waitcnt vmcnt(0)" ::: "memory");
        bf16x8 tb[4];
#pragma unroll
        for (int s2 = 0; s2 < 2; ++s2) { u32x4 w0, w1;
            w0.x = cvtpk(T0[8 * s2], T0[8 * s2 + 1]); w0.y = cvtpk(T0[8 * s2 + 2], T0[8 * s2 + 3]); w0.z = cvtpk(T0[8 * s2 + 4], T0[8 * s2 + 5]); w0.w = cvtpk(T0[8 * s2 + 6], T0[8 * s2 + 7]);
            w1.x = cvtpk(T1[8 * s2], T1[8 * s2 + 1]); w1.y = cvtpk(T1[8 * s2 + 2], T1[8 * s2 + 3]); w1.z = cvtpk(T1[8 * s2 + 4], T1[8 * s2 + 5]); w1.w = cvtpk(T1[8 * s2 + 6], T1[8 * s2 + 7]);
            tb[s2] = __builtin_bit_cast(bf16x8, w0); tb[2 + s2] = __builtin_bit_cast(bf16x8, w1); }
        f32x16 aU, aY;
#pragma unroll
        for (int i = 0; i < 16; ++i) { aU[i] = 0.f; aY[i] = 0.f; }
        { const u32x4 yk = *(const LAS u32x4*)(L + 9216 + 1024 + lane * 16);
            aY[0] = __builtin_bit_cast(float, yk.x << 16); aY[1] = __builtin_bit_cast(float, yk.x & 0xffff0000u); aY[2] = __builtin_bit_cast(float, yk.y << 16); aY[3] = __builtin_bit_cast(float, yk.y & 0xffff0000u);
            aY[4] = __builtin_bit_cast(float, yk.z << 16); aY[5] = __builtin_bit_cast(float, yk.z & 0xffff0000u); aY[6] = __builtin_bit_cast(float, yk.w << 16); aY[7] = __builtin_bit_cast(float, yk.w & 0xffff0000u); }
#pragma unroll
        for (int ks = 0; ks < 4; ++ks) { const bf16x8 fa = lo16 ? *(const LAS bf16x8*)(L + ((ks * 2 + h) * 16 + r) * 16) : zf, fr = lo16 ? *(const LAS bf16x8*)(L + 2048 + ((ks * 2 + h) * 16 + r) * 16) : zf;
            aU = MFMA32(fa, tb[ks], aU); aY = MFMA32(fr, tb[ks], aY); }
        bf16x8 ub;
        { const u32x4 p1 = *(const LAS u32x4*)(L + 9216 + lane * 16); float u[8];
            u[0] = -aU[0] - __builtin_bit_cast(float, p1.x << 16); u[1] = -aU[1] - __builtin_bit_cast(float, p1.x & 0xffff0000u); u[2] = -aU[2] - __builtin_bit_cast(float, p1.y << 16); u[3] = -aU[3] - __builtin_bit_cast(float, p1.y & 0xffff0000u);
            u[4] = -aU[4] - __builtin_bit_cast(float, p1.z << 16); u[5] = -aU[5] - __builtin_bit_cast(float, p1.z & 0xffff0000u); u[6] = -aU[6] - __builtin_bit_cast(float, p1.w << 16); u[7] = -aU[7] - __builtin_bit_cast(float, p1.w & 0xffff0000u);
            u32x4 w_; w_.x = cvtpk(u[0], u[1]); w_.y = cvtpk(u[2], u[3]); w_.z = cvtpk(u[4], u[5]); w_.w = cvtpk(u[6], u[7]); ub = __builtin_bit_cast(bf16x8, w_); }
        { const bf16x8 fh = lo16 ? *(const LAS bf16x8*)(L + 8192 + (h * 16 + r) * 16) : zf; aY = MFMA32(fh, ub, aY); }
        { const bf16x8 fv = *(const LAS bf16x8*)(L + 9216 + 2048 + lane * 16);
            const bf16x8 b0 = *(const LAS bf16x8*)(L + 4096 + lane * 16), b1 = *(const LAS bf16x8*)(L + 4096 + 1024 + lane * 16), k0 = *(const LAS bf16x8*)(L + 6144 + lane * 16), k1 = *(const LAS bf16x8*)(L + 6144 + 1024 + lane * 16);
            T0 = MFMA32(b0, ub, T0); T1 = MFMA32(b1, ub, T1); T0 = MFMA32(k0, fv, T0); T1 = MFMA32(k1, fv, T1);
#pragma unroll
            for (int q = 0; q < 4; ++q) { const f32x4 g0 = *(const LAS f32x4*)(L + 8704 + (h * 16 + 4 * q) * 4), g1 = *(const LAS f32x4*)(L + 8704 + ((2 + h) * 16 + 4 * q) * 4);
                T0[4 * q] *= g0.x; T0[4 * q + 1] *= g0.y; T0[4 * q + 2] *= g0.z; T0[4 * q + 3] *= g0.w; T1[4 * q] *= g1.x; T1[4 * q + 1] *= g1.y; T1[4 * q + 2] *= g1.z; T1[4 * q + 3] *= g1.w; } }
#pragma unroll
        for (int i = 0; i < 8; ++i) yp[((size_t)ck * 16 + (i & 3) + 8 * (i >> 2) + 4 * h) * DRW] = aY[i];
        asm volatile("s_waitcnt lgkmcnt(0)" ::: "memory");
        if (ck + 2 < 256) SQ_DMA(ck & 1, ck + 2);
    }
#undef SQ_DMA
    asm volatile("s_waitcnt vmcnt(0)" ::: "memory");
    __builtin_amdgcn_s_setprio(0);
}

template <bool WITH_V> __device__ __forceinline__ void dma_tile(LAS unsigned char* RW, const bf16* Kb, int key0, unsigned koff, const bf16* Vt, unsigned voff) {
    const char* kp = (const char*)(Kb + (size_t)key0 * 64) + koff;
#pragma unroll
    for (int q = 0; q < 4; ++q) __builtin_amdgcn_global_load_lds((const unsigned*)(kp + 1024 * q), (LAS unsigned*)(RW + q * 1024), 16, 0, 0);
    if (WITH_V) { const char* vp = (const char*)(Vt + (size_t)(key0 >> 5) * 2048) + voff;
#pragma unroll
        for (int q = 0; q < 4; ++q) __builtin_amdgcn_global_load_lds((const unsigned*)(vp + 1024 * q), (LAS unsigned*)(RW + (4 + q) * 1024), 16, 0, 0); }
}
template <bool WITH_V> __device__ __forceinline__ void read_tile(const LAS unsigned char* RW, unsigned krd, unsigned vrd, bf16x8 (&kf)[4], bf16x8 (&vf)[2][2], bool younger) {
    if (younger) { if (WITH_V) asm volatile("s_waitcnt vmcnt(8)" ::: "memory"); else asm volatile("s_waitcnt vmcnt(4)" ::: "memory"); } else asm volatile("s_waitcnt vmcnt(0)" ::: "memory");
    const int rk = (krd >> 7) & 7, hh = krd & 1;
#pragma unroll
    for (int ks = 0; ks < 4; ++ks) kf[ks] = *(const LAS bf16x8*)(RW + (krd & ~1u) + (((2 * ks + hh) ^ rk) << 4));
    if (WITH_V) {
#pragma unroll
        for (int q = 0; q < 4; ++q) { const int dt = q >> 1, s = q & 1; const unsigned row = (vrd >> 6) + 32 * dt; vf[dt][s] = *(const LAS bf16x8*)(RW + 4096 + row * 64 + ((((2 * hh + s)) ^ ((row >> 2) & 3)) << 4)); } }
    asm volatile("s_waitcnt lgkmcnt(0)" ::: "memory");
}
__device__ __forceinline__ f32x16 qk_tile(const bf16x8 (&kf)[4], const bf16x8 (&qf)[4]) {
    f32x16 S;
#pragma unroll
    for (int i = 0; i < 16; ++i) S[i] = 0.f;
#pragma unroll
    for (int ks = 0; ks < 4; ++ks) S = MFMA32(kf[ks], qf[ks], S);
    return S;
}
__device__ __forceinline__ void pv_tile(const float (&p)[16], const bf16x8 (&vf)[2][2], f32x16 (&O)[2]) {
#pragma unroll
    for (int s = 0; s < 2; ++s) { u32x4 w; w.x = cvtpk(p[8 * s], p[8 * s + 1]); w.y = cvtpk(p[8 * s + 2], p[8 * s + 3]); w.z = cvtpk(p[8 * s + 4], p[8 * s + 5]); w.w = cvtpk(p[8 * s + 6], p[8 * s + 7]);
        const bf16x8 pf = __builtin_bit_cast(bf16x8, w);
#pragma unroll
        for (int dt = 0; dt < 2; ++dt) O[dt] = MFMA32(vf[dt][s], pf, O[dt]); }
}
__device__ __forceinline__ void att_rest(f32x16& S, const bf16x8 (&vf)[2][2], int key0, int h, bool masked, int klo, int khi, bool colsel, float& m, float& l, f32x16 (&O)[2]) {
    if (masked) { const int kb = key0 + 4 * h;
#pragma unroll
        for (int i = 0; i < 16; ++i) { const int key = kb + (i & 3) + 8 * (i >> 2); S[i] = (key <= khi && key >= klo) ? S[i] : -INFINITY; } }
    float tmax = fmaxf(fmaxf(fmaxf(S[0], S[1]), fmaxf(S[2], S[3])), fmaxf(fmaxf(S[4], S[5]), fmaxf(S[6], S[7])));
    tmax = fmaxf(tmax, fmaxf(fmaxf(fmaxf(S[8], S[9]), fmaxf(S[10], S[11])), fmaxf(fmaxf(S[12], S[13]), fmaxf(S[14], S[15]))));
    tmax = half_max(tmax); tmax = colsel ? tmax : -INFINITY;
    if (__builtin_amdgcn_ballot_w64(tmax > m + 8.0f) != 0ull) {
        const float mn = fmaxf(m, tmax); const float ms = mn == -INFINITY ? 0.f : mn; const float alpha = __builtin_amdgcn_exp2f(m - ms);
        l *= alpha; m = mn;
#pragma unroll
        for (int dt = 0; dt < 2; ++dt)
#pragma unroll
            for (int i = 0; i < 16; ++i) O[dt][i] *= alpha;
    }
    float msx = m == -INFINITY ? 0.f : m; msx = colsel ? msx : INFINITY;
    float p[16]; float ps = 0.f;
#pragma unroll
    for (int i = 0; i < 16; ++i) { p[i] = __builtin_amdgcn_exp2f(S[i] - msx); ps += p[i]; }
    l += half_sum(ps);
    pv_tile(p, vf, O);
}
constexpr int NSA_RING0 = 16384;
static_assert(NSA_RING0 + 8 * 16384 <= LDS_SCRATCH, "attention LDS map");
__device__ __forceinline__ void phase_nsa(const Args& a, int qi, int l, LAS unsigned char* lds, int slot, int lane) {
    OPQ_SI(slot); OPQ_V(lane);
    unsigned char* ws = a.ws + opaque0();
    LAS float* impl = (LAS float*)(lds + slot * 2048);
    LAS unsigned char* RW = lds + NSA_RING0 + slot * 16384;
    const bf16* QR = (const bf16*)(ws + WS_QR); const float* P = (const float*)(ws + WS_P); const float* gate_b = INPTR(a, I_GB) + (size_t)l * 36; bf16* CAT = (bf16*)(ws + WS_CAT);
    unsigned* qctr = (unsigned*)(ws + WS_CTL) + 8192 + 64 * qi;
    const int r = lane & 31, h = lane >> 5, g = r & 3, ql = r >> 2;
    const unsigned koff = (unsigned)((lane >> 3) * 128 + (((lane & 7) ^ ((lane >> 3) & 7)) << 4)), voff = (unsigned)((lane >> 2) * 64 + (((lane & 3) ^ (((lane >> 2) >> 2) & 3)) << 4));
    const unsigned krd = (unsigned)(r * 128) | (unsigned)h, vrd = (unsigned)(r * 64);
    const int myx = (int)(xb_xcc_id() & 7u); int qsel = 0;
    for (;;) {
        int item = 0, qx = 0;
        for (;;) { qx = (myx + qsel) & 7; if (lane == 0) item = (int)atomicAdd(qctr + 8 * qx, 1u); item = __builtin_amdgcn_readfirstlane(item); if (item < 96 * 8 || qsel >= 7) break; ++qsel; }
        if (item >= 96 * 8) break;
        const int up = item >> 3, wave = item & 7, k3 = up / 3, e3 = up - 3 * k3;
        const int bk = e3 < 2 ? qx : 8 + (qx >> 1); const int qt = e3 == 0 ? 63 - 2 * k3 : (e3 == 1 ? 62 - 2 * k3 : 62 - 2 * k3 + (qx & 1));
        const int b = bk / 3, kvh = bk - b * 3;
        const int tile0 = qt * 64, cur = qt; const int qp = tile0 + 8 * wave + ql; const size_t mq = (size_t)b * SEQ + qp; const int head = kvh * 4 + g;
        bf16x8 qf[4];
#pragma unroll
        for (int ks = 0; ks < 4; ++ks) qf[ks] = *(const bf16x8*)(QR + mq * 768 + head * 64 + 16 * ks + 8 * h);
        float g0, g1, g2;
        { const float* gl = P + mq * INP + PO_GL + head * 3; const float* gb = gate_b + head * 3; g0 = sigmoidf_(gl[0] + gb[0]); g1 = sigmoidf_(gl[1] + gb[1]); g2 = sigmoidf_(gl[2] + gb[2]); }
        f32x16 out[2], O[2]; bf16x8 kf[4]; bf16x8 vf[2][2];
#pragma unroll
        for (int dt = 0; dt < 2; ++dt)
#pragma unroll
            for (int i = 0; i < 16; ++i) out[dt][i] = 0.f;
        unsigned long long mymask = (2ull << cur) - 1ull, umask = mymask;
        const int qpw = tile0 + 8 * wave + 7;
        {
            const bf16* Kb = (const bf16*)(ws + WS_KC) + (size_t)(b * 3 + kvh) * NCMPP * 64; const bf16* Vt = (const bf16*)(ws + WS_VCT) + (size_t)(b * 3 + kvh) * 8 * 2048;
            const int nvw = qpw >= 31 ? ((qpw - 31) >> 4) + 1 : 0; const int nvq = qp >= 31 ? ((qp - 31) >> 4) + 1 : 0; const int ntile = (nvw + 31) >> 5;
            const bool need_imp = cur >= 16;
            if (ntile > 0) {
                float m = -INFINITY, ls = 0.f;
                dma_tile<false>(RW, Kb, 0, koff, Vt, voff);
#pragma unroll 1
                for (int kt = 0; kt < ntile; ++kt) { read_tile<false>(RW, krd, vrd, kf, vf, false); if (kt + 1 < ntile) dma_tile<false>(RW, Kb, 32 * (kt + 1), koff, Vt, voff); else dma_tile<true>(RW, Kb, 0, koff, Vt, voff);
                    const f32x16 S = qk_tile(kf, qf);
                    float tmax = -INFINITY; float sv[16];
#pragma unroll
                    for (int i = 0; i < 16; ++i) { const int n = 32 * kt + (i & 3) + 8 * (i >> 2) + 4 * h; sv[i] = n < nvq ? S[i] : -INFINITY; tmax = fmaxf(tmax, sv[i]); }
                    tmax = half_max(tmax); const float mn = fmaxf(m, tmax); const float ms = mn == -INFINITY ? 0.f : mn; float ps = 0.f;
#pragma unroll
                    for (int i = 0; i < 16; ++i) ps += __builtin_amdgcn_exp2f(sv[i] - ms);
                    ls = ls * __builtin_amdgcn_exp2f(m - ms) + half_sum(ps); m = mn; }
                const float ms = m == -INFINITY ? 0.f : m; const float inv = 1.0f / fmaxf(ls, 1.17549435e-38f);
                float carry = 0.f;
#pragma unroll
                for (int dt = 0; dt < 2; ++dt)
#pragma unroll
                    for (int i = 0; i < 16; ++i) O[dt][i] = 0.f;
                if (need_imp) {
#pragma unroll
                    for (int i = 0; i < 8; ++i) impl[i * 64 + lane] = 0.f;
                    WSYNC(); }
#pragma unroll 1
                for (int kt = 0; kt < ntile; ++kt) {
                    read_tile<true>(RW, krd, vrd, kf, vf, false); if (kt + 1 < ntile) dma_tile<true>(RW, Kb, 32 * (kt + 1), koff, Vt, voff);
                    const f32x16 S = qk_tile(kf, qf);
                    float p[16];
#pragma unroll
                    for (int i = 0; i < 16; ++i) { const int n = 32 * kt + (i & 3) + 8 * (i >> 2) + 4 * h; p[i] = n < nvq ? __builtin_amdgcn_exp2f(S[i] - ms) * inv : 0.f; }
                    if (need_imp) {
                        float val[4];
#pragma unroll
                        for (int t = 0; t < 4; ++t) { const float sp = 0.5f * p[4 * t + 3]; const float base = (p[4 * t] + p[4 * t + 1]) + (p[4 * t + 2] + sp); const float rv = other_half(sp, h);
                            val[t] = base + (h ? rv : carry); carry = h ? 0.f : rv; }
#pragma unroll
                        for (int t = 0; t < 4; ++t) { float v = val[t]; v += dpp_f<0xB1>(v); v += dpp_f<0x4E>(v); if (g == 0) impl[ql * 64 + 8 * kt + 2 * t + h] = v; }
                    }
                    pv_tile(p, vf, O);
                }
#pragma unroll
                for (int dt = 0; dt < 2; ++dt)
#pragma unroll
                    for (int i = 0; i < 16; ++i) out[dt][i] = O[dt][i] * g0;
                if (need_imp) {
                    WSYNC();
#pragma unroll 1
                    for (int q = 0; q < 8; ++q) { const float v = impl[q * 64 + lane]; const bool forced = lane == 0 || lane == cur || lane == cur - 1; impl[q * 64 + lane] = lane > cur ? -INFINITY : (forced ? 1e9f : v); }
                    WSYNC();
                    umask = 0ull;
#pragma unroll 1
                    for (int q = 0; q < 8; ++q) { const float sc = impl[q * 64 + lane]; int rank = 0;
#pragma unroll 4
                        for (int i4 = 0; i4 < 16; ++i4) { const f32x4 o = *(const LAS f32x4*)(impl + q * 64 + 4 * i4);
                            rank += (o.x > sc || (o.x == sc && 4 * i4 + 0 < lane)) ? 1 : 0; rank += (o.y > sc || (o.y == sc && 4 * i4 + 1 < lane)) ? 1 : 0;
                            rank += (o.z > sc || (o.z == sc && 4 * i4 + 2 < lane)) ? 1 : 0; rank += (o.w > sc || (o.w == sc && 4 * i4 + 3 < lane)) ? 1 : 0; }
                        const unsigned long long mk = __ballot(lane <= cur && rank < 16);
                        umask |= mk; if (ql == q) mymask = mk; }
                    WSYNC();
                }
            }
        }
        {
            const bf16* Kb = (const bf16*)(ws + WS_KS) + (size_t)(b * 3 + kvh) * SEQ * 64; const bf16* Vt = (const bf16*)(ws + WS_VST) + (size_t)(b * 3 + kvh) * 128 * 2048;
            float m = -INFINITY, ls = 0.f;
#pragma unroll
            for (int dt = 0; dt < 2; ++dt)
#pragma unroll
                for (int i = 0; i < 16; ++i) O[dt][i] = 0.f;
            unsigned long long um = umask; int hf = 0;
#define SEL_NEXT(have, jb, key0) do { have = um != 0ull; if (have) { jb = __builtin_ctzll(um); key0 = 64 * jb + 32 * hf; if (hf == 0 && 64 * jb + 32 <= qpw) hf = 1; else { hf = 0; um &= um - 1ull; } } } while (0)
            bool h0, h1; int j0 = 0, k0 = 0, j1 = 0, k1 = 0, sl = 0;
            SEL_NEXT(h0, j0, k0); if (h0) dma_tile<true>(RW, Kb, k0, koff, Vt, voff);
            SEL_NEXT(h1, j1, k1); if (h1) dma_tile<true>(RW + 8192, Kb, k1, koff, Vt, voff);
#pragma unroll 1
            while (h0) {
                read_tile<true>(RW + sl * 8192, krd, vrd, kf, vf, h1);
                bool h2; int j2 = 0, k2 = 0; SEL_NEXT(h2, j2, k2); if (h2) dma_tile<true>(RW + sl * 8192, Kb, k2, koff, Vt, voff);
                f32x16 S = qk_tile(kf, qf);
                att_rest(S, vf, k0, h, j0 == cur, -0x7fffffff, qp, (mymask >> j0) & 1ull, m, ls, O);
                h0 = h1; j0 = j1; k0 = k1; h1 = h2; j1 = j2; k1 = k2; sl ^= 1;
            }
#undef SEL_NEXT
            const float sc = g1 / fmaxf(ls, 1.17549435e-38f);
#pragma unroll
            for (int dt = 0; dt < 2; ++dt)
#pragma unroll
                for (int i = 0; i < 16; ++i) out[dt][i] += O[dt][i] * sc;
        }
        {
            const bf16* Kb = (const bf16*)(ws + WS_KW) + (size_t)(b * 3 + kvh) * SEQ * 64; const bf16* Vt = (const bf16*)(ws + WS_VWT) + (size_t)(b * 3 + kvh) * 128 * 2048;
            float m = -INFINITY, ls = 0.f;
#pragma unroll
            for (int dt = 0; dt < 2; ++dt)
#pragma unroll
                for (int i = 0; i < 16; ++i) O[dt][i] = 0.f;
            const int q0w = tile0 + 8 * wave; const int lo = q0w - 511 > 0 ? q0w - 511 : 0;
            const int tEnd = (q0w + 7) >> 5; int t = lo >> 5;
            dma_tile<true>(RW, Kb, 32 * t, koff, Vt, voff); if (t + 1 <= tEnd) dma_tile<true>(RW + 8192, Kb, 32 * (t + 1), koff, Vt, voff);
            int sl = 0;
#pragma unroll 1
            for (; t <= tEnd; ++t) {
                read_tile<true>(RW + sl * 8192, krd, vrd, kf, vf, t + 1 <= tEnd);
                if (t + 2 <= tEnd) dma_tile<true>(RW + sl * 8192, Kb, 32 * (t + 2), koff, Vt, voff);
                f32x16 S = qk_tile(kf, qf);
                att_rest(S, vf, 32 * t, h, !(32 * t >= q0w + 7 - 511 && 32 * t + 31 <= q0w), qp - 511, qp, true, m, ls, O);
                sl ^= 1;
            }
            const float sc = g2 / fmaxf(ls, 1.17549435e-38f);
            bf16* op = CAT + mq * DM + DRW + DPOOL + head * 64 + 4 * h;
#pragma unroll
            for (int dt = 0; dt < 2; ++dt)
#pragma unroll
                for (int t2 = 0; t2 < 4; ++t2) { u32x2 w; w.x = cvtpk(out[dt][4 * t2] + O[dt][4 * t2] * sc, out[dt][4 * t2 + 1] + O[dt][4 * t2 + 1] * sc); w.y = cvtpk(out[dt][4 * t2 + 2] + O[dt][4 * t2 + 2] * sc, out[dt][4 * t2 + 3] + O[dt][4 * t2 + 3] * sc);
                    *(u32x2*)(op + 32 * dt + 8 * t2) = w; }
        }
    }
}

__device__ __forceinline__ void phase_rwkv_out(const Args& a, int l, int gw, int NGW, int lane) {
    OPQ_SI(gw); OPQ_V(lane);
    unsigned char* ws = a.ws + opaque0(); const float* YS = (const float*)(ws + WS_YS); const float* vV = (const float*)(ws + WS_SV + 5 * SV_STRIDE); const float* vG = (const float*)(ws + WS_G); const float* SC = (const float*)(ws + WS_SC);
    const float* gng = INPTR(a, I_GNG) + (size_t)l * DRW; const float* gnb = INPTR(a, I_GNB) + (size_t)l * DRW; bf16* CAT = (bf16*)(ws + WS_CAT);
    for (int id = gw; id < MTOK * 12; id += NGW) { const int m = id / 12, h = id - m * 12, c = h * 64 + lane; const size_t o = (size_t)m * DRW + c;
        const float y = YS[o]; const float mean = wave_sum(y) * (1.f / 64.f); const float d = y - mean; const float var = wave_sum(d * d) * (1.f / 64.f);
        const float yn = d * (1.f / sqrtf(var + GN_EPS)) * gng[c] + gnb[c]; const float bonus = SC[((size_t)m * 12 + h) * 4 + 2] * vV[o];
        CAT[(size_t)m * DM + c] = (bf16)f2bf((yn + bonus) * vG[o]); }
}

template <int PHMASK> __global__ void __launch_bounds__(NTHR, 2) fwd(Args args) {
    extern __shared__ __attribute__((aligned(16))) unsigned char lds_raw[];
    LAS unsigned char* lds = (LAS unsigned char*)lds_raw;
    const int tid = threadIdx.x, lane = tid & 63, wave = __builtin_amdgcn_readfirstlane(tid >> 6);
    const int G = gridDim.x, bid = blockIdx.x; const int gw = bid * NWAVES + wave, NGW = G * NWAVES;
    unsigned char* ws = args.ws;
    for (int u = tid; u < (LDS_BYTES - LDS_SCRATCH) / 4; u += NTHR) ((LAS unsigned*)(lds + LDS_SCRATCH))[u] = 0u;
    __syncthreads();
    const int lo = args.ph_lo, hi = args.ph_hi;
    XcdBarrier bar; bar.bar = (unsigned*)(ws + WS_CTL) + 4096; bar.x = 0; bar.st = nullptr;
    if (hi - lo > 1) bar = xcd_barrier_post((unsigned*)(ws + WS_CTL) + 4096, (volatile LAS unsigned*)(lds + MISC_OFF) + 8);
#define IN(k) (lo <= (k) && (k) < hi)
#define PHEN(j) (((PHMASK) >> (j)) & 1)
#ifndef REP_MASK
#define REP_MASK 0
#endif
#define SEAM(k) do { if ((k) + 1 < hi) xcd_barrier(bar); } while (0)
    bf16* XB = (bf16*)(ws + WS_XB); bf16* Hb = (bf16*)(ws + WS_H); float* Y = (float*)(ws + WS_YR); float* STATS = (float*)(ws + WS_STATS); float* Pm = (float*)(ws + WS_P); bf16* CAT = (bf16*)(ws + WS_CAT);

    if (PHEN(0) && IN(0)) { phase_prologue(args, bid * NTHR + tid, G * NTHR); SEAM(0); }
    for (int l = 0; l < NLAYER; ++l) {
        const int pb = 1 + 14 * l;
        for (int rep = 0; rep < (((REP_MASK) >> 1) & 1 ? 2 : 1); ++rep) if (PHEN(1) && IN(pb + 0)) { phase_wconv(args, l, lds, gw, NGW, wave, lane); SEAM(pb + 0); }
        for (int rep = 0; rep < (((REP_MASK) >> 2) & 1 ? 2 : 1); ++rep) if (PHEN(2) && IN(pb + 1)) {
            pg8::Gemm g{XB, (const bf16*)(ws + WS_WUP1), MTOK, NUP, DM}; pg8::StaticOrder S; S.init(MTOK, NUP, G, bid); pg8::EpiSwiGLU E{Hb, DFF};
            pg8::gemm_phase<pg8::EpiSwiGLU, pg8::StaticOrder, true, true>(lds, g, S, E); SEAM(pb + 1); }
        for (int rep = 0; rep < (((REP_MASK) >> 3) & 1 ? 2 : 1); ++rep) if (PHEN(3) && IN(pb + 2)) {
            pg8::Gemm g{Hb, (const bf16*)(ws + WS_WDN1), MTOK, DM, DFF}; pg8::StaticOrder S; S.init(MTOK, DM, G, bid); pg8::EpiResid E{l == 0 ? INPTR(args, I_X) : Y, Y, DM, ALPHA, 0.5f, l == 0 ? 0 : 1};
            pg8::gemm_phase<pg8::EpiResid, pg8::StaticOrder, true, true>(lds, g, S, E); SEAM(pb + 2); }
        for (int rep = 0; rep < (((REP_MASK) >> 4) & 1 ? 2 : 1); ++rep) if (PHEN(4) && IN(pb + 3)) { phase_ln(Y, INPTR(args, I_LN1G) + (size_t)l * DM, INPTR(args, I_LN1B) + (size_t)l * DM, nullptr, XB, STATS, gw, NGW, lane); SEAM(pb + 3); }
        for (int rep = 0; rep < (((REP_MASK) >> 5) & 1 ? 2 : 1); ++rep) if (PHEN(5) && IN(pb + 4)) {
            pg8::Gemm g{XB, (const bf16*)(ws + WS_WIN), MTOK, INP, DM}; pg8::StaticOrder S; S.init(MTOK, INP, G, bid); pg8::EpiF32 E{Pm, INP};
            pg8::gemm_phase<pg8::EpiF32, pg8::StaticOrder, true, true>(lds, g, S, E); SEAM(pb + 4); }
        for (int rep = 0; rep < (((REP_MASK) >> 6) & 1 ? 2 : 1); ++rep) if (PHEN(6) && IN(pb + 5)) { phase_m1(args, l, lds, bid, G, tid, wave, lane); SEAM(pb + 5); }
        for (int rep = 0; rep < (((REP_MASK) >> 7) & 1 ? 2 : 1); ++rep) if (PHEN(7) && IN(pb + 6)) { phase_scan_prep(args, lds, gw, NGW, wave, lane); SEAM(pb + 6); }
        for (int rep = 0; rep < (((REP_MASK) >> 8) & 1 ? 2 : 1); ++rep) if (PHEN(8) && IN(pb + 7)) { for (int r2 = 0; r2 < (((REP_MASK) >> 20) & 1 ? 2 : 1); ++r2) { if (bid < 96 && wave == 0) scan_seq(args, lds, bid, lane); } for (int r3 = 0; r3 < (((REP_MASK) >> 21) & 1 ? 2 : 1); ++r3) if (!(bid < 96 && wave == 1)) phase_nsa(args, l + 4 * rep + 8 * r3, l, lds, wave, lane); SEAM(pb + 7); }
        for (int rep = 0; rep < (((REP_MASK) >> 9) & 1 ? 2 : 1); ++rep) if (PHEN(9) && IN(pb + 8)) { phase_rwkv_out(args, l, gw, NGW, lane); SEAM(pb + 8); }
        for (int rep = 0; rep < (((REP_MASK) >> 10) & 1 ? 2 : 1); ++rep) if (PHEN(10) && IN(pb + 9)) {
            pg8::Gemm g{CAT, (const bf16*)(ws + WS_WOUT), MTOK, DM, DM}; pg8::StaticOrder S; S.init(MTOK, DM, G, bid); pg8::EpiResid E{Y, Y, DM, ALPHA, 1.0f, 1};
            pg8::gemm_phase<pg8::EpiResid, pg8::StaticOrder, true, true>(lds, g, S, E); SEAM(pb + 9); }
        for (int rep = 0; rep < (((REP_MASK) >> 11) & 1 ? 2 : 1); ++rep) if (PHEN(11) && IN(pb + 10)) { phase_ln(Y, INPTR(args, I_LN2G) + (size_t)l * DM, INPTR(args, I_LN2B) + (size_t)l * DM, nullptr, XB, STATS, gw, NGW, lane); SEAM(pb + 10); }
        for (int rep = 0; rep < (((REP_MASK) >> 12) & 1 ? 2 : 1); ++rep) if (PHEN(12) && IN(pb + 11)) {
            pg8::Gemm g{XB, (const bf16*)(ws + WS_WUP2), MTOK, NUP, DM}; pg8::StaticOrder S; S.init(MTOK, NUP, G, bid); pg8::EpiSwiGLU E{Hb, DFF};
            pg8::gemm_phase<pg8::EpiSwiGLU, pg8::StaticOrder, true, true>(lds, g, S, E); SEAM(pb + 11); }
        for (int rep = 0; rep < (((REP_MASK) >> 13) & 1 ? 2 : 1); ++rep) if (PHEN(13) && IN(pb + 12)) {
            pg8::Gemm g{Hb, (const bf16*)(ws + WS_WDN2), MTOK, DM, DFF}; pg8::StaticOrder S; S.init(MTOK, DM, G, bid); pg8::EpiResid E{Y, Y, DM, ALPHA, 0.5f, 1};
            pg8::gemm_phase<pg8::EpiResid, pg8::StaticOrder, true, true>(lds, g, S, E); SEAM(pb + 12); }
        for (int rep = 0; rep < (((REP_MASK) >> 14) & 1 ? 2 : 1); ++rep) if (PHEN(14) && IN(pb + 13)) { phase_ln(Y, INPTR(args, I_LN3G) + (size_t)l * DM, INPTR(args, I_LN3B) + (size_t)l * DM, l == NLAYER - 1 ? args.out : nullptr, XB, STATS, gw, NGW, lane); SEAM(pb + 13); }
    }
#undef IN
#undef SEAM
}

#ifndef ONE_MASK
#define ONE_MASK 0xFFFFF
#endif
#ifndef MK_ONE_LAUNCH
#define MK_ONE_LAUNCH 1
#endif
typedef void (*kern_t)(Args);
extern "C" void kernel_launch(void* const* d_in, const int* in_sizes, int n_in, void* d_out, int out_size, void* d_ws, size_t ws_size, hipStream_t stream) {
    static int grid = 0;
#if MK_ONE_LAUNCH
    static const kern_t kerns[1] = {fwd<ONE_MASK>};
    constexpr int NK = 1;
#else
    static const kern_t kerns[15] = {fwd<1 << 0>, fwd<1 << 1>, fwd<1 << 2>, fwd<1 << 3>, fwd<1 << 4>, fwd<1 << 5>, fwd<1 << 6>, fwd<1 << 7>, fwd<1 << 8>, fwd<1 << 9>, fwd<1 << 10>, fwd<1 << 11>, fwd<1 << 12>, fwd<1 << 13>, fwd<1 << 14>};
    constexpr int NK = 15;
#endif
    if (grid == 0) {
        if (n_in != 34 || out_size != MTOK * DM || ws_size < WS_END) { fprintf(stderr, "kernel_launch: unexpected shapes (n_in %d, out %d, ws %zu; need ws >= %zu)\n", n_in, out_size, ws_size, (size_t)WS_END); grid = -1; return; }
        int dev = 0, cus = 0;
        if (hipGetDevice(&dev) != hipSuccess || hipDeviceGetAttribute(&cus, hipDeviceAttributeMultiprocessorCount, dev) != hipSuccess) { grid = -1; return; }
        for (int i = 0; i < NK; ++i) if (hipFuncSetAttribute((const void*)kerns[i], hipFuncAttributeMaxDynamicSharedMemorySize, LDS_BYTES) != hipSuccess) { fprintf(stderr, "kernel_launch: hipFuncSetAttribute failed\n"); grid = -1; return; }
        int per_cu = 0;
        if (hipOccupancyMaxActiveBlocksPerMultiprocessor(&per_cu, (const void*)kerns[0], NTHR, LDS_BYTES) != hipSuccess || per_cu < 1) fprintf(stderr, "kernel_launch: occupancy query says %d blocks per CU\n", per_cu);
        (void)hipGetLastError();
        grid = cus;
    }
    if (grid < 0) return;
    (void)hipMemsetAsync((char*)d_ws + WS_CTL, 0, CTL_ZERO_BYTES, stream);
    Args a{};
    for (int i = 0; i < 34; ++i) a.in[i] = (const float*)d_in[i];
    a.out = (float*)d_out; a.ws = (unsigned char*)d_ws;
#if MK_ONE_LAUNCH
    a.ph_lo = 0; a.ph_hi = NPH;
    hipLaunchKernelGGL(kerns[0], dim3(grid), dim3(NTHR), LDS_BYTES, stream, a);
#else
#ifndef HOST_REP
#define HOST_REP 0
#endif
    for (int k = 0; k < NPH; ++k) { a.ph_lo = k; a.ph_hi = k + 1; const int j = k == 0 ? 0 : (k - 1) % 14 + 1;
        for (int rep = 0; rep < (((HOST_REP) >> j) & 1 ? 2 : 1); ++rep) {
            if (rep && j == 8) (void)hipMemsetAsync((char*)d_ws + WS_CTL + (8192 + 64 * ((k - 1) / 14)) * 4, 0, 256, stream);
            hipLaunchKernelGGL(kerns[j], dim3(grid), dim3(NTHR), LDS_BYTES, stream, a); } }
#endif
}
```

Before: 14.33 ms.

## Fold LayerNorm into GEMM epilogues via row stats and gamma-folded weights

```diff
diff --git a/kernel.hip b/kernel.hip
--- a/kernel.hip
+++ b/kernel.hip
@@ -31,58 +31,117 @@
 
 __device__ __forceinline__ unsigned cvt_pk_bf16(float lo, float hi) { unsigned r; asm volatile("v_cvt_pk_bf16_f32 %0, %1, %2" : "=v"(r) : "v"(lo), "v"(hi)); return r; }
 typedef float f32x2 __attribute__((ext_vector_type(2)));
+constexpr int A_MT = 16384, A_DM = 2048, A_GWBW = 12 * A_MT * 2, A_GWN = 27136, A_LNGB = A_GWBW + 4 * 2 * A_GWN;
+#define PG8_GAS __attribute__((address_space(1)))
+template <class T> __device__ __forceinline__ PG8_GAS T* uni_ptr(T* p) { const unsigned long long v = (unsigned long long)p; const unsigned lo = __builtin_amdgcn_readfirstlane((unsigned)v), hi = __builtin_amdgcn_readfirstlane((unsigned)(v >> 32)); return (PG8_GAS T*)(((unsigned long long)hi << 32) | lo); }
+__device__ __forceinline__ f32x2 ln_stats(const float* aux, int q, int row) { const f32x2 s = *(const f32x2*)(aux + ((size_t)q * A_MT + row) * 2); const float mean = s.x * (1.0f / A_DM);
+    const float var = s.y * (1.0f / A_DM) - mean * mean; return (f32x2){mean, 1.0f / sqrtf(var + 1e-5f)}; }
 struct EpiSwiGLU {
     static constexpr bool PERM = true, AFTER_DRAIN = false;
-    bf16_t* H; int ldh;
-    __device__ __forceinline__ void operator()(const f32x4 (&acc)[2][2][4][2], const Unit& u, int wr, int wc, int fr, int fq) const {
+    bf16_t* H; int ldh; const float* aux; int q, gwo;
+    __device__ __forceinline__ void operator()(const f32x4 (&acc)[2][2][4][2], const Unit& u, int wr, int wc, int fr, int fq, PG8_LAS unsigned char* xl) const {
         const int row0 = u.pm * BM + wr * 64 + fr, col0 = u.pn * HALF + wc * 32 + 8 * fq;
+        const float* gwa = aux + A_GWBW + gwo + col0; const float* stp = aux + ((size_t)(q < 0 ? 0 : q) * A_MT + row0) * 2;
+        f32x4 ga[2], gb[2], ba[2], bb[2]; f32x2 sr[8];
+#pragma unroll
+        for (int n = 0; n < 2; ++n) { ga[n] = (f32x4){0.f, 0.f, 0.f, 0.f}; gb[n] = ga[n]; ba[n] = ga[n]; bb[n] = ga[n]; }
+#pragma unroll
+        for (int k = 0; k < 8; ++k) sr[k] = (f32x2){0.f, (float)A_DM * (1.0f - 1e-5f)};
+        if (q >= 0) {
+#pragma unroll
+            for (int n = 0; n < 2; ++n) { ga[n] = *(const f32x4*)(gwa + 4 * n); gb[n] = *(const f32x4*)(gwa + 5504 + 4 * n); ba[n] = *(const f32x4*)(gwa + A_GWN + 4 * n); bb[n] = *(const f32x4*)(gwa + A_GWN + 5504 + 4 * n); }
+#pragma unroll
+            for (int k = 0; k < 8; ++k) sr[k] = *(const f32x2*)(stp + ((k >> 2) * HALF + (k & 3) * 16) * 2);
+        }
+        asm volatile("" ::: "memory");
 #pragma unroll
         for (int ai = 0; ai < 2; ++ai)
 #pragma unroll
-            for (int m = 0; m < 4; ++m) { bf16_t* rowp = H + (size_t)(row0 + ai * HALF + m * 16) * ldh + col0;
+            for (int m = 0; m < 4; ++m) { const int row = row0 + ai * HALF + m * 16; bf16_t* rowp = H + (size_t)row * ldh + col0;
+                const float mean = sr[ai * 4 + m].x * (1.0f / A_DM), rstd = 1.0f / sqrtf(sr[ai * 4 + m].y * (1.0f / A_DM) - mean * mean + 1e-5f);
                 float hv[8];
 #pragma unroll
-                for (int n = 0; n < 2; ++n)
-#pragma unroll
-                    for (int i = 0; i < 4; ++i) { const float a = acc[ai][0][m][n][i], b = acc[ai][1][m][n][i];
-                        const float e = __builtin_amdgcn_exp2f(a * -1.44269504089f); hv[n * 4 + i] = a * __builtin_amdgcn_rcpf(1.0f + e) * b; }
+                for (int n = 0; n < 2; ++n) {
+#pragma unroll
+                    for (int i = 0; i < 4; ++i) { const float a = (acc[ai][0][m][n][i] - mean * ga[n][i]) * rstd + ba[n][i], b = (acc[ai][1][m][n][i] - mean * gb[n][i]) * rstd + bb[n][i];
+                        const float e = __builtin_amdgcn_exp2f(a * -1.44269504089f); hv[n * 4 + i] = a * __builtin_amdgcn_rcpf(1.0f + e) * b; } }
                 u32x4 w; w.x = cvt_pk_bf16(hv[0], hv[1]); w.y = cvt_pk_bf16(hv[2], hv[3]); w.z = cvt_pk_bf16(hv[4], hv[5]); w.w = cvt_pk_bf16(hv[6], hv[7]);
-                *(u32x4*)rowp = w; }
+                *(u32x4*)rowp = w; asm volatile("" ::: "memory"); }
     }
 };
 struct EpiResid {
     static constexpr bool PERM = false, AFTER_DRAIN = false;
-    const float* X; float* Y; int ldc; float alpha, s; int ln;
-    __device__ __forceinline__ void operator()(const f32x4 (&acc)[2][2][4][2], const Unit& u, int wr, int wc, int fr, int fq) const {
-        const int row0 = u.pm * BM + wr * 64 + fr, col0 = u.pn * BM + wc * 32 + 4 * fq;
-#pragma unroll
-        for (int ai = 0; ai < 2; ++ai)
-#pragma unroll
-            for (int m = 0; m < 4; ++m) { const int row = row0 + ai * HALF + m * 16; const size_t off = (size_t)row * ldc + col0;
-                const float* stats = Y + (size_t)16384 * 2048; const float* lng = stats + 2 * 16384; const float* lnb = lng + 2048;
-                f32x2 st = {0.f, 1.f}; if (ln) st = *(const f32x2*)(stats + 2 * (size_t)row);
-#pragma unroll
-                for (int bj = 0; bj < 2; ++bj)
-#pragma unroll
-                    for (int n = 0; n < 2; ++n) { f32x4 xv = *(const f32x4*)(X + off + bj * HALF + n * 16);
-                        if (ln) { const f32x4 gv = *(const f32x4*)(lng + col0 + bj * HALF + n * 16), bv = *(const f32x4*)(lnb + col0 + bj * HALF + n * 16); xv = (xv - st.x) * st.y * gv + bv; }
-                        *(f32x4*)(Y + off + bj * HALF + n * 16) = xv * alpha + acc[ai][bj][m][n] * s; }
-                asm volatile("" ::: "memory"); }
+    const float* X; float* Y; bf16_t* YB; int ldc; float alpha, s; int qp, qn;
+    __device__ __forceinline__ void operator()(const f32x4 (&acc)[2][2][4][2], const Unit& u, int wr, int wc, int fr, int fq, PG8_LAS unsigned char* xl) const {
+        const int urow0 = __builtin_amdgcn_readfirstlane(u.pm * BM + wr * 64), ucol0 = __builtin_amdgcn_readfirstlane(u.pn * BM + wc * 32); const unsigned lob = (unsigned)(fr * ldc + 4 * fq) * 4u;
+        float al_ = alpha, sc_ = s; asm volatile("" : "+s"(al_), "+s"(sc_));
+        const PG8_GAS float* Xu = uni_ptr(X); PG8_GAS float* Yu = uni_ptr(Y); PG8_GAS bf16_t* YBu = uni_ptr(YB);
+        PG8_GAS float* aux = Yu + (size_t)A_MT * A_DM; const PG8_GAS float* lng = aux + A_LNGB + (size_t)(qp < 0 ? 0 : qp) * 2 * A_DM + ucol0 + 4 * fq; const PG8_GAS float* lnb = lng + A_DM;
+        PG8_LAS float* wl = (PG8_LAS float*)(xl + (wr * 4 + wc) * 2048); PG8_LAS float* wacc = wl + 256;
+#pragma unroll
+        for (int e = 0; e < 2; ++e) { const int k = 2 * fq + e, j = 16 * k + fr; f32x2 st = {0.f, 1.f};
+            if (qp >= 0) { const f32x2 sr = *(const PG8_GAS f32x2*)(aux + ((size_t)qp * A_MT + urow0 + (k >> 2) * HALF + (k & 3) * 16 + fr) * 2); const float mean = sr.x * (1.0f / A_DM);
+                st.x = mean; st.y = 1.0f / sqrtf(sr.y * (1.0f / A_DM) - mean * mean + 1e-5f); }
+            *(PG8_LAS f32x2*)(wl + 2 * j) = st; *(PG8_LAS f32x2*)(wacc + 2 * j) = (f32x2){0.f, 0.f}; }
+        asm volatile("s_waitcnt lgkmcnt(0)" ::: "memory");
+#pragma unroll
+        for (int c = 0; c < 4; ++c) { const int ai = c >> 1, bj = c & 1;
+            f32x4 gv[2], bv[2];
+#pragma unroll
+            for (int n = 0; n < 2; ++n) { gv[n] = (f32x4){1.f, 1.f, 1.f, 1.f}; bv[n] = (f32x4){0.f, 0.f, 0.f, 0.f}; }
+            if (qp >= 0) {
+#pragma unroll
+                for (int n = 0; n < 2; ++n) { gv[n] = *(const PG8_GAS f32x4*)(lng + bj * HALF + n * 16); bv[n] = *(const PG8_GAS f32x4*)(lnb + bj * HALF + n * 16); } }
+            f32x4 xv[4][2];
+#pragma unroll
+            for (int m = 0; m < 4; ++m) { int ur = urow0 + ai * HALF + m * 16; asm volatile("" : "+s"(ur));
+#pragma unroll
+                for (int n = 0; n < 2; ++n) xv[m][n] = *(const PG8_GAS f32x4*)((const PG8_GAS char*)(Xu + (size_t)ur * ldc + ucol0 + bj * HALF + n * 16) + lob); }
+            asm volatile("" ::: "memory");
+#pragma unroll
+            for (int m = 0; m < 4; ++m) { int ur = urow0 + ai * HALF + m * 16; asm volatile("" : "+s"(ur)); const size_t uoff = (size_t)ur * ldc + ucol0 + bj * HALF;
+                const int j = 16 * (ai * 4 + m) + fr; const f32x2 st = *(const PG8_LAS f32x2*)(wl + 2 * j); float p1 = 0.f, p2 = 0.f;
+#pragma unroll
+                for (int n = 0; n < 2; ++n) {
+                    const f32x4 x = (xv[m][n] - st.x) * st.y * gv[n] + bv[n];
+                    const f32x4 y = x * al_ + acc[ai][bj][m][n] * sc_;
+                    *(PG8_GAS f32x4*)((PG8_GAS char*)(Yu + uoff + n * 16) + lob) = y;
+                    typedef unsigned u32x2_ __attribute__((ext_vector_type(2))); u32x2_ wb; wb.x = cvt_pk_bf16(y.x, y.y); wb.y = cvt_pk_bf16(y.z, y.w); *(PG8_GAS u32x2_*)((PG8_GAS char*)(YBu + uoff + n * 16) + (lob >> 1)) = wb;
+                    p1 += (y.x + y.y) + (y.z + y.w); p2 += (y.x * y.x + y.y * y.y) + (y.z * y.z + y.w * y.w); }
+                __hip_atomic_fetch_add(wacc + 2 * j, p1, __ATOMIC_RELAXED, __HIP_MEMORY_SCOPE_WORKGROUP); __hip_atomic_fetch_add(wacc + 2 * j + 1, p2, __ATOMIC_RELAXED, __HIP_MEMORY_SCOPE_WORKGROUP); }
+            asm volatile("" ::: "memory"); }
+        asm volatile("s_waitcnt lgkmcnt(0)" ::: "memory");
+#pragma unroll
+        for (int e = 0; e < 2; ++e) { const int k = 2 * fq + e, j = 16 * k + fr; const f32x2 t = *(const PG8_LAS f32x2*)(wacc + 2 * j);
+            PG8_GAS float* sp = aux + ((size_t)qn * A_MT + urow0 + (k >> 2) * HALF + (k & 3) * 16 + fr) * 2;
+            __hip_atomic_fetch_add(sp, t.x, __ATOMIC_RELAXED, __HIP_MEMORY_SCOPE_AGENT); __hip_atomic_fetch_add(sp + 1, t.y, __ATOMIC_RELAXED, __HIP_MEMORY_SCOPE_AGENT); }
+        asm volatile("s_waitcnt lgkmcnt(0)" ::: "memory");
     }
 };
 struct EpiF32 {
     static constexpr bool PERM = false, AFTER_DRAIN = false;
-    float* C; int ldc;
-    __device__ __forceinline__ void operator()(const f32x4 (&acc)[2][2][4][2], const Unit& u, int wr, int wc, int fr, int fq) const {
+    float* C; int ldc; const float* aux; int q, gwo;
+    __device__ __forceinline__ void operator()(const f32x4 (&acc)[2][2][4][2], const Unit& u, int wr, int wc, int fr, int fq, PG8_LAS unsigned char* xl) const {
         const int row0 = u.pm * BM + wr * 64 + fr, col0 = u.pn * BM + wc * 32 + 4 * fq;
+        const float* gw = aux + A_GWBW + gwo + col0; const float* stp = aux + ((size_t)q * A_MT + row0) * 2;
+        f32x4 g4[2][2], b4[2][2]; f32x2 sr[8];
+#pragma unroll
+        for (int bj = 0; bj < 2; ++bj)
+#pragma unroll
+            for (int n = 0; n < 2; ++n) { g4[bj][n] = *(const f32x4*)(gw + bj * HALF + n * 16); b4[bj][n] = *(const f32x4*)(gw + A_GWN + bj * HALF + n * 16); }
+#pragma unroll
+        for (int k = 0; k < 8; ++k) sr[k] = *(const f32x2*)(stp + ((k >> 2) * HALF + (k & 3) * 16) * 2);
+        asm volatile("" ::: "memory");
 #pragma unroll
         for (int ai = 0; ai < 2; ++ai)
 #pragma unroll
-            for (int m = 0; m < 4; ++m) { float* rowp = C + (size_t)(row0 + ai * HALF + m * 16) * ldc + col0;
+            for (int m = 0; m < 4; ++m) { const int row = row0 + ai * HALF + m * 16; float* rowp = C + (size_t)row * ldc + col0;
+                const float mean = sr[ai * 4 + m].x * (1.0f / A_DM), rstd = 1.0f / sqrtf(sr[ai * 4 + m].y * (1.0f / A_DM) - mean * mean + 1e-5f);
 #pragma unroll
                 for (int bj = 0; bj < 2; ++bj)
 #pragma unroll
-                    for (int n = 0; n < 2; ++n) *(f32x4*)(rowp + bj * HALF + n * 16) = acc[ai][bj][m][n]; }
+                    for (int n = 0; n < 2; ++n) *(f32x4*)(rowp + bj * HALF + n * 16) = (acc[ai][bj][m][n] - g4[bj][n] * mean) * rstd + b4[bj][n];
+                asm volatile("" ::: "memory"); }
     }
 };
 
@@ -177,7 +236,7 @@
             }
         }
         if constexpr (ALIGN_EPI) { if (wr == 0) PG8_BAR; }
-        if constexpr (!Epi::AFTER_DRAIN) { E(acc, cur, wr, wc, fr, fq); S.done(cur); }
+        if constexpr (!Epi::AFTER_DRAIN) { E(acc, cur, wr, wc, fr, fq, lds + STAGE_BYTES); S.done(cur); }
         if (!has_next) break;
 #pragma unroll
         for (int a = 0; a < 2; ++a)
@@ -244,8 +303,10 @@
 constexpr size_t WS_W1T = WS_PWT + 4 * 128 * 128 * 2, WS_W2CT = WS_W1T + 2 * 256 * 2048 * 2, WS_CBIAS = WS_W2CT + 2 * 64 * 256 * 2;
 constexpr size_t WS_SPREC = 1073 * MiB;
 constexpr size_t SPREC_BYTES = 15360, WS_YR = WS_SPREC + (size_t)NB * 12 * 256 * SPREC_BYTES + MiB;
-constexpr size_t WS_STATS = WS_YR + 128 * MiB;
-constexpr size_t WS_END = WS_STATS + MiB;
+constexpr int GWN = NUP + INP + NUP;
+constexpr size_t WS_AUX = WS_YR + 128 * MiB;
+constexpr size_t AUX_ST = 0, AUX_GWBW = AUX_ST + (size_t)12 * MTOK * 2 * 4, AUX_ZERO_BYTES = AUX_GWBW + (size_t)NLAYER * 2 * GWN * 4, AUX_LNGB = (AUX_ZERO_BYTES + 255) & ~(size_t)255;
+constexpr size_t WS_END = WS_AUX + AUX_LNGB + (size_t)12 * 2 * DM * 4 + MiB;
 static_assert(WS_CBIAS + 2 * 256 * 4 <= WS_END, "small weights map");
 
 constexpr int LDS_SCRATCH = 147456;
@@ -354,11 +415,20 @@
 #define INPTR(a, idx) ((a).in[(idx) + opaque0()])
 enum { I_X = 0, I_UP1, I_DN1, I_LN1G, I_LN1B, I_WIN, I_MU, I_W0, I_W2, I_A0, I_A2, I_G2, I_KK, I_KA, I_RK, I_GNG, I_GNB, I_PW, I_PB, I_PS, I_PEK, I_PEV, I_CK1, I_CK2, I_CV1, I_CV2, I_GB, I_WOUT, I_LN2G, I_LN2B, I_UP2, I_DN2, I_LN3G, I_LN3B };
 
-__device__ __forceinline__ void transpose_item(const float* W, int K, int Nsrc, bf16* WT, int dst0, LAS float* scr, int k0, int n0, int lane) {
+template <bool LN = false> __device__ __forceinline__ void transpose_item(const float* W, int K, int Nsrc, bf16* WT, int dst0, LAS float* scr, int k0, int n0, int lane, const float* lng = nullptr, const float* lnb = nullptr, float* gwp = nullptr) {
     const int c4 = lane & 15, rq = lane >> 4; const int n = n0 + 4 * c4; const bool ok = n < Nsrc;
     const float* wp = W + (size_t)(k0 + rq) * Nsrc + n;
+    f32x4 sg = {0.f, 0.f, 0.f, 0.f}, sb = sg;
 #pragma unroll 8
-    for (int i = 0; i < 16; ++i) { const f32x4 v = ok ? *(const f32x4*)(wp + (size_t)(4 * i) * Nsrc) : (f32x4){0.f, 0.f, 0.f, 0.f}; LAS float* d = scr + (4 * i + rq) * 65 + 4 * c4; d[0] = v.x; d[1] = v.y; d[2] = v.z; d[3] = v.w; }
+    for (int i = 0; i < 16; ++i) { f32x4 v = ok ? *(const f32x4*)(wp + (size_t)(4 * i) * Nsrc) : (f32x4){0.f, 0.f, 0.f, 0.f};
+        if constexpr (LN) { const float g = lng[k0 + 4 * i + rq], b = lnb[k0 + 4 * i + rq]; sb += v * b; v = v * g; sg += v; }
+        LAS float* d = scr + (4 * i + rq) * 65 + 4 * c4; d[0] = v.x; d[1] = v.y; d[2] = v.z; d[3] = v.w; }
+    if constexpr (LN) {
+#pragma unroll
+        for (int e = 0; e < 4; ++e) { sg[e] += __shfl_xor(sg[e], 16); sg[e] += __shfl_xor(sg[e], 32); sb[e] += __shfl_xor(sb[e], 16); sb[e] += __shfl_xor(sb[e], 32); }
+        if (rq == 0 && ok) {
+#pragma unroll
+            for (int e = 0; e < 4; ++e) { __hip_atomic_fetch_add((GAS float*)gwp + n + e, sg[e], __ATOMIC_RELAXED, __HIP_MEMORY_SCOPE_AGENT); __hip_atomic_fetch_add((GAS float*)gwp + GWN + n + e, sb[e], __ATOMIC_RELAXED, __HIP_MEMORY_SCOPE_AGENT); } } }
     LDS_WAIT();
     const int c = lane & 7;
 #pragma unroll
@@ -373,20 +443,27 @@
     OPQ_SI(gw); OPQ_SI(wave); OPQ_V(lane);
     LAS float* scr = (LAS float*)(lds + wave * 16640);
     unsigned char* ws = a.ws + opaque0();
+    float* gwl = (float*)(ws + WS_AUX + AUX_GWBW) + (size_t)l * 2 * GWN;
+    {
+        const int gt = gw * 64 + lane; if (gt < 3 * 2 * (DM / 4)) { const int j = gt / (2 * (DM / 4)), r2 = gt - j * 2 * (DM / 4), isb = r2 / (DM / 4), c4_ = r2 - isb * (DM / 4);
+            const float* src = (j == 0 ? (isb ? INPTR(a, I_LN1B) : INPTR(a, I_LN1G)) : j == 1 ? (isb ? INPTR(a, I_LN2B) : INPTR(a, I_LN2G)) : (isb ? INPTR(a, I_LN3B) : INPTR(a, I_LN3G))) + (size_t)l * DM;
+            ((f32x4*)(ws + WS_AUX + AUX_LNGB))[((size_t)(3 * l + j) * 2 + isb) * (DM / 4) + c4_] = ((const f32x4*)src)[c4_]; } }
     constexpr int I_UP = (DM / 64) * (NUP / 64), I_DN = (DFF / 64) * (DM / 64), I_IN = (DM / 64) * (INP / 64), I_OUT = (DM / 64) * (DM / 64);
     constexpr int NIT = 2 * I_UP + 2 * I_DN + I_IN + I_OUT + 12 + 12 + 24 + 16 + 256 + 8;
     for (int it = gw; it < NIT; it += NGW) {
         int r = it;
         if (r < 2 * I_UP) { const int which = r / I_UP; r -= which * I_UP; const int nblk = NUP / 64, kb = r / nblk, nb = r % nblk;
             const float* W = a.in[which ? I_UP2 : I_UP1] + (size_t)l * DM * NUP; bf16* WT = (bf16*)(ws + (which ? WS_WUP2 : WS_WUP1));
-            transpose_item(W, DM, NUP, WT, up_dst_row(64 * nb), scr, 64 * kb, 64 * nb, lane); continue; }
+            const float* lg = which ? INPTR(a, I_LN2G) + (size_t)l * DM : (l > 0 ? INPTR(a, I_LN3G) + (size_t)(l - 1) * DM : nullptr);
+            const float* lb = which ? INPTR(a, I_LN2B) + (size_t)l * DM : (l > 0 ? INPTR(a, I_LN3B) + (size_t)(l - 1) * DM : nullptr);
+            if (lg) transpose_item<true>(W, DM, NUP, WT, up_dst_row(64 * nb), scr, 64 * kb, 64 * nb, lane, lg, lb, gwl + (which ? NUP + INP : 0)); else transpose_item<false>(W, DM, NUP, WT, up_dst_row(64 * nb), scr, 64 * kb, 64 * nb, lane); continue; }
         r -= 2 * I_UP;
         if (r < 2 * I_DN) { const int which = r / I_DN; r -= which * I_DN; const int nblk = DM / 64, kb = r / nblk, nb = r % nblk;
             const float* W = a.in[which ? I_DN2 : I_DN1] + (size_t)l * DFF * DM; bf16* WT = (bf16*)(ws + (which ? WS_WDN2 : WS_WDN1));
             transpose_item(W, DFF, DM, WT, 64 * nb, scr, 64 * kb, 64 * nb, lane); continue; }
         r -= 2 * I_DN;
         if (r < I_IN) { const int nblk = INP / 64, kb = r / nblk, nb = r % nblk;
-            transpose_item(INPTR(a, I_WIN) + (size_t)l * DM * INC, DM, INC, (bf16*)(ws + WS_WIN), 64 * nb, scr, 64 * kb, 64 * nb, lane); continue; }
+            transpose_item<true>(INPTR(a, I_WIN) + (size_t)l * DM * INC, DM, INC, (bf16*)(ws + WS_WIN), 64 * nb, scr, 64 * kb, 64 * nb, lane, INPTR(a, I_LN1G) + (size_t)l * DM, INPTR(a, I_LN1B) + (size_t)l * DM, gwl + NUP); continue; }
         r -= I_IN;
         if (r < I_OUT) { const int nblk = DM / 64, kb = r / nblk, nb = r % nblk;
             transpose_item(INPTR(a, I_WOUT) + (size_t)l * DM * DM, DM, DM, (bf16*)(ws + WS_WOUT), 64 * nb, scr, 64 * kb, 64 * nb, lane); continue; }
@@ -417,10 +494,19 @@
 #pragma unroll
     for (int j = 0; j < 8; ++j) { gv[j] = ((const f32x4*)g)[64 * j + lane]; bv[j] = ((const f32x4*)b)[64 * j + lane]; }
     if (gw < NWAVES) { f32x4* gd = (f32x4*)(stats + 2 * MTOK) + gw * 64 + lane; gd[0] = ((const f32x4*)g)[gw * 64 + lane]; gd[512] = ((const f32x4*)b)[gw * 64 + lane]; }
+    f32x4 nx[8];
+    { const f32x4* yr0 = (const f32x4*)(Y + (size_t)(gw < MTOK ? gw : 0) * DM) + lane;
+#pragma unroll
+        for (int j = 0; j < 8; ++j) nx[j] = yr0[64 * j]; }
     for (int m = gw; m < MTOK; m += NGW) {
-        const f32x4* yr = (const f32x4*)(Y + (size_t)m * DM) + lane; f32x4 v[8]; float s = 0.f;
-#pragma unroll
-        for (int j = 0; j < 8; ++j) { v[j] = yr[64 * j]; s += (v[j].x + v[j].y) + (v[j].z + v[j].w); }
+        f32x4 v[8]; float s = 0.f;
+#pragma unroll
+        for (int j = 0; j < 8; ++j) v[j] = nx[j];
+        { const int mn = m + NGW < MTOK ? m + NGW : m; const f32x4* yrn = (const f32x4*)(Y + (size_t)mn * DM) + lane;
+#pragma unroll
+            for (int j = 0; j < 8; ++j) nx[j] = yrn[64 * j]; }
+#pragma unroll
+        for (int j = 0; j < 8; ++j) s += (v[j].x + v[j].y) + (v[j].z + v[j].w);
         const float mean = wave_sum(s) * (1.f / DM); float s2 = 0.f;
 #pragma unroll
         for (int j = 0; j < 8; ++j) { v[j] = v[j] - mean; s2 += (v[j].x * v[j].x + v[j].y * v[j].y) + (v[j].z * v[j].z + v[j].w * v[j].w); }
@@ -447,7 +533,14 @@
 __device__ __forceinline__ unsigned cvtpk(float lo, float hi) { unsigned r; asm volatile("v_cvt_pk_bf16_f32 %0, %1, %2" : "=v"(r) : "v"(lo), "v"(hi)); return r; }
 __device__ __forceinline__ float half32_sum(float v) { v = row16_sum(v); float a = v, b = v; asm volatile("s_nop 1\n\tv_permlane16_swap_b32 %0, %1" : "+v"(a), "+v"(b)); return a + b; }
 __device__ __forceinline__ int vt_pos(int k) { return 16 * ((k >> 2) & 1) + 8 * (k >> 4) + 4 * ((k >> 3) & 1) + (k & 3); }
-
+__device__ __forceinline__ float fexp(float x) { return __builtin_amdgcn_exp2f(x * 1.4426950408889634f); }
+__device__ __forceinline__ float fsigmoid(float x) { return __builtin_amdgcn_rcpf(1.0f + __builtin_amdgcn_exp2f(x * -1.4426950408889634f)); }
+__device__ __forceinline__ float ftanh(float x) { const float xc = fminf(fmaxf(x, -15.f), 15.f); return 1.0f - 2.0f * __builtin_amdgcn_rcpf(1.0f + __builtin_amdgcn_exp2f(xc * 2.8853900817779268f)); }
+__device__ __forceinline__ float fsoftplus(float z) { return z > 20.f ? z : __builtin_amdgcn_logf(1.0f + __builtin_amdgcn_exp2f(z * 1.4426950408889634f)) * 0.6931471805599453f; }
+
+#ifndef REP_MASK
+#define REP_MASK 0
+#endif
 #ifndef M1_PREFETCH
 #define M1_PREFETCH 1
 #endif
@@ -459,14 +552,16 @@
     unsigned char* ws = a.ws + opaque0(); const float* P = (const float*)(ws + WS_P);
     const int r = lane & 31, h = lane >> 5;
     const f32x2* rope = (const f32x2*)(ws + WS_ROPE);
+    for (int rp1 = 0; rp1 < (((REP_MASK) >> 22) & 1 ? 2 : 1); ++rp1)
     for (int unit = bid; unit < MTOK / 64; unit += G) {
         const int t0 = unit * 64, b = t0 >> 12, s0 = t0 & (SEQ - 1);
         LAS bf16* XL = (LAS bf16*)lds;
         LAS bf16* ZL = (LAS bf16*)(lds + 64 * XP * 2);
         { const float* mu = INPTR(a, I_MU) + (size_t)l * RWC;
+#pragma unroll 8
             for (int i = tid; i < 64 * 256; i += NTHR) { const int tt = i >> 8, j = i & 255, col = 2304 + j; const int m = t0 + tt;
                 const float pc = P[(size_t)m * INP + col]; const float pp = (s0 + tt) > 0 ? P[(size_t)(m - 1) * INP + col] : 0.f; const float v = pc + (pp - pc) * mu[col];
-                const float f = j < 64 ? tanhf(v) : (j < 128 ? v : sigmoidf_(v)); XL[tt * XP + j] = (bf16)f2bf(f); }
+                const float f = j < 64 ? ftanh(v) : (j < 128 ? v : fsigmoid(v)); XL[tt * XP + j] = (bf16)f2bf(f); }
             {
                 const int ch = tid, gi = ch >> 7, win = 2 << gi; const float* pp = P + (size_t)t0 * INP + PO_POOL + ch; float sum = 0.f;
                 for (int j = 1; j < win; ++j) if (s0 - j >= 0) sum += pp[-(ptrdiff_t)j * INP];
@@ -519,8 +614,8 @@
                     for (int t = 0; t < 2; ++t) { const float* L = ld[i & 1] + 6 * t;
                         const float rc = L[0], kc = L[1], vc = L[2], rp = L[3], kp = L[4], vp = L[5];
                         rr[t] = rc + (rp - rc) * pmr[t]; kv[t] = kc + (kp - kc) * pmk[t]; vv[t] = vc + (vp - vc) * pmv[t];
-                        const float uu = pw0[t] + aU[t][i]; const float z = -uu; const float sp = z > 20.f ? z : log1pf(expf(z)); dec[t] = expf(-expf(-sp - 0.5f));
-                        av[t] = sigmoidf_(pa0[t] + aA[t][i]);
+                        const float uu = pw0[t] + aU[t][i]; const float z = -uu; const float sp = fsoftplus(z); dec[t] = fexp(-fexp(-sp - 0.5f));
+                        av[t] = fsigmoid(pa0[t] + aA[t][i]);
                         kr[t] = kv[t] * pkk[t]; km[t] = kv[t] * (1.0f + (av[t] - 1.0f) * pka[t]);
                         ss += kr[t] * kr[t]; s1 += kr[t] * av[t] * rr[t]; s2 += km[t] * rr[t]; s3 += rr[t] * km[t] * prk[t]; }
                     ss = half32_sum(ss); s1 = half32_sum(s1); s2 = half32_sum(s2); s3 = half32_sum(s3);
@@ -572,16 +667,28 @@
             int tid_c = tid; OPQ_V(tid_c); const int tid = tid_c;
             bf16* QR = (bf16*)(ws + WS_QR); bf16* KS = (bf16*)(ws + WS_KS); bf16* KW = (bf16*)(ws + WS_KW); bf16* VST = (bf16*)(ws + WS_VST); bf16* VWT = (bf16*)(ws + WS_VWT);
             LAS float* T0 = (LAS float*)lds; LAS float* T1 = T0 + 64 * 193;
-            for (int i = tid; i < 64 * 1152; i += NTHR) { const int tt = i / 1152, c = i - tt * 1152; const int m = t0 + tt, s = s0 + tt; const float* pr = P + (size_t)m * INP;
-                int src; bf16* dst; float scale = 1.f;
-                if (c < 768) { src = PO_Q + c; dst = QR + (size_t)m * 768 + c; scale = 0.125f * 1.4426950408889634f; }
-                else if (c < 960) { const int cc = c - 768; src = PO_KS + cc; dst = KS + (((size_t)(b * 3 + (cc >> 6)) * 128 + (s >> 5)) * 32 + (s & 31)) * 64 + (cc & 63); }
-                else { const int cc = c - 960; src = PO_KW + cc; dst = KW + (((size_t)(b * 3 + (cc >> 6)) * 128 + (s >> 5)) * 32 + (s & 31)) * 64 + (cc & 63); }
-                const int d = c & 63; float v = pr[src];
-                if (d < 16) { const f32x2 cs = rope[s * 8 + (d & 7)]; v = d < 8 ? v * cs.x - pr[src + 8] * cs.y : v * cs.x + pr[src - 8] * cs.y; }
-                *dst = (bf16)f2bf(v * scale); }
-            for (int i = tid; i < 64 * 384; i += NTHR) { const int tt = i / 384, c = i - tt * 384; const float* pr = P + (size_t)(t0 + tt) * INP;
-                if (c < 192) T0[tt * 193 + c] = pr[PO_VS + c]; else T1[tt * 193 + (c - 192)] = pr[PO_VW + (c - 192)]; }
+#pragma unroll 1
+            for (int c = tid; c < 1152; c += NTHR) {
+                int src; float scale = 1.f; const int d = c & 63; const bool isq = c < 768; const int cc = isq ? c : (c < 960 ? c - 768 : c - 960);
+                bf16* dbase;
+                if (isq) { src = PO_Q + c; dbase = QR + (size_t)t0 * 768 + c; scale = 0.125f * 1.4426950408889634f; }
+                else if (c < 960) { src = PO_KS + cc; dbase = KS + ((size_t)(b * 3 + (cc >> 6)) * SEQ + s0) * 64 + (cc & 63); }
+                else { src = PO_KW + cc; dbase = KW + ((size_t)(b * 3 + (cc >> 6)) * SEQ + s0) * 64 + (cc & 63); }
+                const int dstep = isq ? 768 : 64; const bool rot = d < 16; const int po = d < 8 ? 8 : -8; const float sg = d < 8 ? -1.f : 1.f;
+                const float* pr = P + (size_t)t0 * INP + src; const f32x2* rp = rope + s0 * 8 + (d & 7);
+#pragma unroll 1
+                for (int t8 = 0; t8 < 64; t8 += 8) { float v[8], pv[8]; f32x2 cs[8];
+#pragma unroll
+                    for (int e = 0; e < 8; ++e) { v[e] = pr[(size_t)(t8 + e) * INP]; pv[e] = pr[(size_t)(t8 + e) * INP + (rot ? po : 0)]; cs[e] = rp[(t8 + e) * 8]; }
+#pragma unroll
+                    for (int e = 0; e < 8; ++e) { const float o = rot ? v[e] * cs[e].x + sg * pv[e] * cs[e].y : v[e]; dbase[(size_t)(t8 + e) * dstep] = (bf16)f2bf(o * scale); } } }
+            if (tid < 384) { const int c = tid; const float* pr = P + (size_t)t0 * INP + (c < 192 ? PO_VS + c : PO_VW + (c - 192)); LAS float* td = c < 192 ? T0 + c : T1 + (c - 192);
+#pragma unroll 1
+                for (int t8 = 0; t8 < 64; t8 += 16) { float v[16];
+#pragma unroll
+                    for (int e = 0; e < 16; ++e) v[e] = pr[(size_t)(t8 + e) * INP];
+#pragma unroll
+                    for (int e = 0; e < 16; ++e) td[(t8 + e) * 193] = v[e]; } }
             __syncthreads();
             for (int i = tid; i < 384 * 64; i += NTHR) { const int c2 = i >> 6, tok = i & 63; const int which = c2 >= 192, c = which ? c2 - 192 : c2;
                 const float v = (which ? T1 : T0)[tok * 193 + c]; const int sk = s0 + tok;
@@ -593,6 +700,7 @@
         int lane_d = lane; OPQ_V(lane_d); const int r = lane_d & 31, h = lane_d >> 5;
         LAS bf16* HL = (LAS bf16*)lds;
         bf16* KC = (bf16*)(ws + WS_KC); bf16* VCT = (bf16*)(ws + WS_VCT);
+        for (int rp2 = 0; rp2 < (((REP_MASK) >> 23) & 1 ? 2 : 1); ++rp2)
         for (int u = bid; u < 2 * NB * 3 * 8; u += G) {
             const int ten = u / 96, q = u - ten * 96, b = q / 24, q2 = q - b * 24, hh = q2 >> 3, nt = q2 & 7, n0 = 32 * nt;
             const bf16* W1T = (const bf16*)(ws + WS_W1T) + (size_t)ten * 256 * 2048 + (size_t)(32 * wave + r) * 2048 + 8 * h;
@@ -619,7 +727,7 @@
 #undef CMP_LOAD
             {
 #pragma unroll
-                for (int i = 0; i < 16; ++i) { const float x = acc[i]; const float gl = 0.5f * x * (1.0f + tanhf(0.7978845608028654f * (x + 0.044715f * x * x * x)));
+                for (int i = 0; i < 16; ++i) { const float x = acc[i]; const float gl = 0.5f * x * (1.0f + ftanh(0.7978845608028654f * (x + 0.044715f * x * x * x)));
                     HL[((i & 3) + 8 * (i >> 2) + 4 * h) * HP + 32 * wave + r] = (bf16)f2bf(gl); } }
             __syncthreads();
             if (wave < 2) {
@@ -1000,10 +1108,14 @@
     OPQ_SI(gw); OPQ_V(lane);
     unsigned char* ws = a.ws + opaque0(); const float* YS = (const float*)(ws + WS_YS); const float* vV = (const float*)(ws + WS_SV + 5 * SV_STRIDE); const float* vG = (const float*)(ws + WS_G); const float* SC = (const float*)(ws + WS_SC);
     const float* gng = INPTR(a, I_GNG) + (size_t)l * DRW; const float* gnb = INPTR(a, I_GNB) + (size_t)l * DRW; bf16* CAT = (bf16*)(ws + WS_CAT);
-    for (int id = gw; id < MTOK * 12; id += NGW) { const int m = id / 12, h = id - m * 12, c = h * 64 + lane; const size_t o = (size_t)m * DRW + c;
-        const float y = YS[o]; const float mean = wave_sum(y) * (1.f / 64.f); const float d = y - mean; const float var = wave_sum(d * d) * (1.f / 64.f);
-        const float yn = d * (1.f / sqrtf(var + GN_EPS)) * gng[c] + gnb[c]; const float bonus = SC[((size_t)m * 12 + h) * 4 + 2] * vV[o];
-        CAT[(size_t)m * DM + c] = (bf16)f2bf((yn + bonus) * vG[o]); }
+    for (int id0 = gw * 4; id0 < MTOK * 12; id0 += NGW * 4) {
+        float y[4], vv[4], gg[4], bc[4]; int cc[4], mm[4]; size_t oo[4];
+#pragma unroll
+        for (int e = 0; e < 4; ++e) { const int id = id0 + e, m = id / 12, h = id - m * 12; cc[e] = h * 64 + lane; mm[e] = m; oo[e] = (size_t)m * DRW + cc[e]; y[e] = YS[oo[e]]; vv[e] = vV[oo[e]]; gg[e] = vG[oo[e]]; bc[e] = SC[((size_t)m * 12 + h) * 4 + 2]; }
+#pragma unroll
+        for (int e = 0; e < 4; ++e) { const float mean = wave_sum(y[e]) * (1.f / 64.f); const float d = y[e] - mean; const float var = wave_sum(d * d) * (1.f / 64.f);
+            const float yn = d * (1.f / sqrtf(var + GN_EPS)) * gng[cc[e]] + gnb[cc[e]];
+            CAT[(size_t)mm[e] * DM + cc[e]] = (bf16)f2bf((yn + bc[e] * vv[e]) * gg[e]); } }
 }
 
 template <int PHMASK> __global__ void __launch_bounds__(NTHR, 2) fwd(Args args) {
@@ -1019,41 +1131,39 @@
     if (hi - lo > 1) bar = xcd_barrier_post((unsigned*)(ws + WS_CTL) + 4096, (volatile LAS unsigned*)(lds + MISC_OFF) + 8);
 #define IN(k) (lo <= (k) && (k) < hi)
 #define PHEN(j) (((PHMASK) >> (j)) & 1)
-#ifndef REP_MASK
-#define REP_MASK 0
-#endif
+
 #define SEAM(k) do { if ((k) + 1 < hi) xcd_barrier(bar); } while (0)
-    bf16* XB = (bf16*)(ws + WS_XB); bf16* Hb = (bf16*)(ws + WS_H); float* Y = (float*)(ws + WS_YR); float* STATS = (float*)(ws + WS_STATS); float* Pm = (float*)(ws + WS_P); bf16* CAT = (bf16*)(ws + WS_CAT);
+    bf16* XB = (bf16*)(ws + WS_XB); bf16* Hb = (bf16*)(ws + WS_H); float* Y = (float*)(ws + WS_YR); const float* AUX = (const float*)(ws + WS_AUX); float* Pm = (float*)(ws + WS_P); bf16* CAT = (bf16*)(ws + WS_CAT);
 
     if (PHEN(0) && IN(0)) { phase_prologue(args, bid * NTHR + tid, G * NTHR); SEAM(0); }
     for (int l = 0; l < NLAYER; ++l) {
         const int pb = 1 + 14 * l;
         for (int rep = 0; rep < (((REP_MASK) >> 1) & 1 ? 2 : 1); ++rep) if (PHEN(1) && IN(pb + 0)) { phase_wconv(args, l, lds, gw, NGW, wave, lane); SEAM(pb + 0); }
         for (int rep = 0; rep < (((REP_MASK) >> 2) & 1 ? 2 : 1); ++rep) if (PHEN(2) && IN(pb + 1)) {
-            pg8::Gemm g{XB, (const bf16*)(ws + WS_WUP1), MTOK, NUP, DM}; pg8::StaticOrder S; S.init(MTOK, NUP, G, bid); pg8::EpiSwiGLU E{Hb, DFF};
+            pg8::Gemm g{XB, (const bf16*)(ws + WS_WUP1), MTOK, NUP, DM}; pg8::StaticOrder S; S.init(MTOK, NUP, G, bid); pg8::EpiSwiGLU E{Hb, DFF, AUX, 3 * l - 1, l * 2 * GWN};
             pg8::gemm_phase<pg8::EpiSwiGLU, pg8::StaticOrder, true, true>(lds, g, S, E); SEAM(pb + 1); }
         for (int rep = 0; rep < (((REP_MASK) >> 3) & 1 ? 2 : 1); ++rep) if (PHEN(3) && IN(pb + 2)) {
-            pg8::Gemm g{Hb, (const bf16*)(ws + WS_WDN1), MTOK, DM, DFF}; pg8::StaticOrder S; S.init(MTOK, DM, G, bid); pg8::EpiResid E{l == 0 ? INPTR(args, I_X) : Y, Y, DM, ALPHA, 0.5f, l == 0 ? 0 : 1};
+            pg8::Gemm g{Hb, (const bf16*)(ws + WS_WDN1), MTOK, DM, DFF}; pg8::StaticOrder S; S.init(MTOK, DM, G, bid); pg8::EpiResid E{l == 0 ? INPTR(args, I_X) : Y, Y, XB, DM, ALPHA, 0.5f, 3 * l - 1, 3 * l};
             pg8::gemm_phase<pg8::EpiResid, pg8::StaticOrder, true, true>(lds, g, S, E); SEAM(pb + 2); }
-        for (int rep = 0; rep < (((REP_MASK) >> 4) & 1 ? 2 : 1); ++rep) if (PHEN(4) && IN(pb + 3)) { phase_ln(Y, INPTR(args, I_LN1G) + (size_t)l * DM, INPTR(args, I_LN1B) + (size_t)l * DM, nullptr, XB, STATS, gw, NGW, lane); SEAM(pb + 3); }
+        for (int rep = 0; rep < (((REP_MASK) >> 4) & 1 ? 2 : 1); ++rep) if (false && PHEN(4) && IN(pb + 3)) { phase_ln(Y, INPTR(args, I_LN1G) + (size_t)l * DM, INPTR(args, I_LN1B) + (size_t)l * DM, nullptr, XB, (float*)AUX, gw, NGW, lane); SEAM(pb + 3); }
         for (int rep = 0; rep < (((REP_MASK) >> 5) & 1 ? 2 : 1); ++rep) if (PHEN(5) && IN(pb + 4)) {
-            pg8::Gemm g{XB, (const bf16*)(ws + WS_WIN), MTOK, INP, DM}; pg8::StaticOrder S; S.init(MTOK, INP, G, bid); pg8::EpiF32 E{Pm, INP};
+            pg8::Gemm g{XB, (const bf16*)(ws + WS_WIN), MTOK, INP, DM}; pg8::StaticOrder S; S.init(MTOK, INP, G, bid); pg8::EpiF32 E{Pm, INP, AUX, 3 * l, l * 2 * GWN + NUP};
             pg8::gemm_phase<pg8::EpiF32, pg8::StaticOrder, true, true>(lds, g, S, E); SEAM(pb + 4); }
         for (int rep = 0; rep < (((REP_MASK) >> 6) & 1 ? 2 : 1); ++rep) if (PHEN(6) && IN(pb + 5)) { phase_m1(args, l, lds, bid, G, tid, wave, lane); SEAM(pb + 5); }
         for (int rep = 0; rep < (((REP_MASK) >> 7) & 1 ? 2 : 1); ++rep) if (PHEN(7) && IN(pb + 6)) { phase_scan_prep(args, lds, gw, NGW, wave, lane); SEAM(pb + 6); }
         for (int rep = 0; rep < (((REP_MASK) >> 8) & 1 ? 2 : 1); ++rep) if (PHEN(8) && IN(pb + 7)) { for (int r2 = 0; r2 < (((REP_MASK) >> 20) & 1 ? 2 : 1); ++r2) { if (bid < 96 && wave == 0) scan_seq(args, lds, bid, lane); } for (int r3 = 0; r3 < (((REP_MASK) >> 21) & 1 ? 2 : 1); ++r3) if (!(bid < 96 && wave == 1)) phase_nsa(args, l + 4 * rep + 8 * r3, l, lds, wave, lane); SEAM(pb + 7); }
         for (int rep = 0; rep < (((REP_MASK) >> 9) & 1 ? 2 : 1); ++rep) if (PHEN(9) && IN(pb + 8)) { phase_rwkv_out(args, l, gw, NGW, lane); SEAM(pb + 8); }
         for (int rep = 0; rep < (((REP_MASK) >> 10) & 1 ? 2 : 1); ++rep) if (PHEN(10) && IN(pb + 9)) {
-            pg8::Gemm g{CAT, (const bf16*)(ws + WS_WOUT), MTOK, DM, DM}; pg8::StaticOrder S; S.init(MTOK, DM, G, bid); pg8::EpiResid E{Y, Y, DM, ALPHA, 1.0f, 1};
+            pg8::Gemm g{CAT, (const bf16*)(ws + WS_WOUT), MTOK, DM, DM}; pg8::StaticOrder S; S.init(MTOK, DM, G, bid); pg8::EpiResid E{Y, Y, XB, DM, ALPHA, 1.0f, 3 * l, 3 * l + 1};
             pg8::gemm_phase<pg8::EpiResid, pg8::StaticOrder, true, true>(lds, g, S, E); SEAM(pb + 9); }
-        for (int rep = 0; rep < (((REP_MASK) >> 11) & 1 ? 2 : 1); ++rep) if (PHEN(11) && IN(pb + 10)) { phase_ln(Y, INPTR(args, I_LN2G) + (size_t)l * DM, INPTR(args, I_LN2B) + (size_t)l * DM, nullptr, XB, STATS, gw, NGW, lane); SEAM(pb + 10); }
+        for (int rep = 0; rep < (((REP_MASK) >> 11) & 1 ? 2 : 1); ++rep) if (false && PHEN(11) && IN(pb + 10)) { phase_ln(Y, INPTR(args, I_LN2G) + (size_t)l * DM, INPTR(args, I_LN2B) + (size_t)l * DM, nullptr, XB, (float*)AUX, gw, NGW, lane); SEAM(pb + 10); }
         for (int rep = 0; rep < (((REP_MASK) >> 12) & 1 ? 2 : 1); ++rep) if (PHEN(12) && IN(pb + 11)) {
-            pg8::Gemm g{XB, (const bf16*)(ws + WS_WUP2), MTOK, NUP, DM}; pg8::StaticOrder S; S.init(MTOK, NUP, G, bid); pg8::EpiSwiGLU E{Hb, DFF};
+            pg8::Gemm g{XB, (const bf16*)(ws + WS_WUP2), MTOK, NUP, DM}; pg8::StaticOrder S; S.init(MTOK, NUP, G, bid); pg8::EpiSwiGLU E{Hb, DFF, AUX, 3 * l + 1, l * 2 * GWN + NUP + INP};
             pg8::gemm_phase<pg8::EpiSwiGLU, pg8::StaticOrder, true, true>(lds, g, S, E); SEAM(pb + 11); }
         for (int rep = 0; rep < (((REP_MASK) >> 13) & 1 ? 2 : 1); ++rep) if (PHEN(13) && IN(pb + 12)) {
-            pg8::Gemm g{Hb, (const bf16*)(ws + WS_WDN2), MTOK, DM, DFF}; pg8::StaticOrder S; S.init(MTOK, DM, G, bid); pg8::EpiResid E{Y, Y, DM, ALPHA, 0.5f, 1};
+            pg8::Gemm g{Hb, (const bf16*)(ws + WS_WDN2), MTOK, DM, DFF}; pg8::StaticOrder S; S.init(MTOK, DM, G, bid); pg8::EpiResid E{Y, Y, XB, DM, ALPHA, 0.5f, 3 * l + 1, 3 * l + 2};
             pg8::gemm_phase<pg8::EpiResid, pg8::StaticOrder, true, true>(lds, g, S, E); SEAM(pb + 12); }
-        for (int rep = 0; rep < (((REP_MASK) >> 14) & 1 ? 2 : 1); ++rep) if (PHEN(14) && IN(pb + 13)) { phase_ln(Y, INPTR(args, I_LN3G) + (size_t)l * DM, INPTR(args, I_LN3B) + (size_t)l * DM, l == NLAYER - 1 ? args.out : nullptr, XB, STATS, gw, NGW, lane); SEAM(pb + 13); }
+        for (int rep = 0; rep < (((REP_MASK) >> 14) & 1 ? 2 : 1); ++rep) if (l == NLAYER - 1 && PHEN(14) && IN(pb + 13)) { phase_ln(Y, INPTR(args, I_LN3G) + (size_t)l * DM, INPTR(args, I_LN3B) + (size_t)l * DM, args.out, XB, (float*)(ws + WS_SC), gw, NGW, lane); SEAM(pb + 13); }
     }
 #undef IN
 #undef SEAM
@@ -1087,6 +1197,7 @@
     }
     if (grid < 0) return;
     (void)hipMemsetAsync((char*)d_ws + WS_CTL, 0, CTL_ZERO_BYTES, stream);
+    (void)hipMemsetAsync((char*)d_ws + WS_AUX, 0, AUX_ZERO_BYTES, stream);
     Args a{};
     for (int i = 0; i < 34; ++i) a.in[i] = (const float*)d_in[i];
     a.out = (float*)d_out; a.ws = (unsigned char*)d_ws;
```

After: 13.92 ms. 2.9% less time.
